# Kernel optimization log

Hardware: AMD Instinct MI355X
Metric: run time of the kernel (lower is better)

Reference implementation:

```python
"""Two layers of a hybrid diffusion / flow-matching backbone over latent tokens with an un-noised context prefix.

Inputs: x (BATCH, SEQ, D_MODEL) latent tokens of a flattened grid (row = t // GRID_W, col = t % GRID_W);
c (BATCH, D_MODEL) per-sample conditioning vector; ctx (BATCH, CTX_LEN, D_MODEL) context tokens;
c_ctx (D_MODEL,) learned constant modulation vector for context tokens; per-layer weights stacked on a
leading DEPTH axis. Output: latent stream (BATCH, SEQ, D_MODEL).

Each layer: adaLN-modulated parallel head groups [global GQA | 2-D Fourier | windowed GQA + sink] sharing one
input projection and one output projection, DeepNorm post-LN; then adaLN-modulated expert-choice SwiGLU MoE,
DeepNorm post-LN. Context tokens share all weights, are modulated by c_ctx and read only context tokens.
"""
import jax
import jax.numpy as jnp
from jax import lax

D_MODEL = 1024
BATCH = 8
SEQ = 4096
DEPTH = 2

CTX_LEN = 256
GRID_W = 64
HEAD_DIM = 64
Q_BLOCK = 128
ROPE_BASE = 10000.0
A_HEADS = D_MODEL // (2 * HEAD_DIM)
A_KV_HEADS = 2
B_GROUPS = 4
B_GROUP_DIM = D_MODEL // (4 * B_GROUPS)
C_HEADS = D_MODEL // (4 * HEAD_DIM)
C_KV_HEADS = 2
WINDOW = 128
N_EXPERTS = 16
EC_CAPACITY_FACTOR = 2
EXPERT_FF = 2 * D_MODEL

A_Q = A_HEADS * HEAD_DIM
A_KV = A_KV_HEADS * HEAD_DIM
B_W = B_GROUPS * B_GROUP_DIM
C_Q = C_HEADS * HEAD_DIM
C_KV = C_KV_HEADS * HEAD_DIM
MIX_WIDTH = A_Q + B_W + C_Q
QU_WIDTH = A_Q + C_Q + B_W
IN_WIDTH = QU_WIDTH + 2 * A_KV + 2 * C_KV

LN_EPS = 1e-5
RMS_EPS = 1e-6
NEG_INF = -1e30
DEEPNORM_ALPHA = (2 * DEPTH) ** 0.25
DEEPNORM_BETA = (8 * DEPTH) ** -0.25


def _layer_norm(x):
    xf = x.astype(jnp.float32)
    mu = jnp.mean(xf, -1, keepdims=True)
    var = jnp.mean(jnp.square(xf - mu), -1, keepdims=True)
    return ((xf - mu) * lax.rsqrt(var + LN_EPS)).astype(x.dtype)


def _post_norm(res, g, b):
    return _layer_norm(res) * g + b


def _modulate(x, shift, scale):
    return _layer_norm(x) * (1 + scale) + shift


def _rms_norm(x, g):
    xf = x.astype(jnp.float32)
    y = xf * lax.rsqrt(jnp.mean(jnp.square(xf), -1, keepdims=True) + RMS_EPS)
    return y.astype(x.dtype) * g


def _rope_2d_tables(n_tokens, dtype):
    rows = n_tokens // GRID_W
    row = jnp.repeat(jnp.arange(rows, dtype=jnp.int32), GRID_W)
    col = jnp.tile(jnp.arange(GRID_W, dtype=jnp.int32), rows)
    axis_dim = HEAD_DIM // 2
    inv_freq = ROPE_BASE ** (-jnp.arange(0, axis_dim, 2, dtype=jnp.float32) / axis_dim)
    ang = jnp.stack([row[:, None] * inv_freq, col[:, None] * inv_freq], axis=1)
    return jnp.cos(ang).astype(dtype), jnp.sin(ang).astype(dtype)


def _apply_rope_2d(x, cos, sin):
    b, s, h, dh = x.shape
    xr = x.reshape(b, s, h, 2, 2, dh // 4)
    x1, x2 = xr[..., 0, :], xr[..., 1, :]
    cs, sn = cos[None, :, None], sin[None, :, None]
    out = jnp.stack([x1 * cs - x2 * sn, x2 * cs + x1 * sn], axis=-2)
    return out.reshape(b, s, h, dh)


def _heads(p, n):
    b, t, _ = p.shape
    return p.reshape(b, t, n, HEAD_DIM)


def _group_q(q, n_kv):
    b, t, h, dh = q.shape
    return q.reshape(b, t, n_kv, h // n_kv, dh)


def _split_qu(p):
    return p[..., :A_Q], p[..., A_Q:A_Q + C_Q], p[..., A_Q + C_Q:QU_WIDTH]


def _split_kv(p):
    ka = _heads(p[..., :A_KV], A_KV_HEADS)
    va = _heads(p[..., A_KV:2 * A_KV], A_KV_HEADS)
    kc = _heads(p[..., 2 * A_KV:2 * A_KV + C_KV], C_KV_HEADS)
    vc = _heads(p[..., 2 * A_KV + C_KV:], C_KV_HEADS)
    return ka, va, kc, vc


def _dense_block_attention(q, k, v):
    b, s, hkv, g, dh = q.shape
    nb = s // Q_BLOCK
    qb = jnp.moveaxis(q.reshape(b, nb, Q_BLOCK, hkv, g, dh), 1, 0)
    scale = dh ** -0.5

    def one(qblk):
        sc = jnp.einsum('bqhgd,bkhd->bhgqk', qblk, k).astype(jnp.float32) * scale
        p = jax.nn.softmax(sc, axis=-1).astype(v.dtype)
        return jnp.einsum('bhgqk,bkhd->bqhgd', p, v)

    out = lax.map(one, qb)
    return jnp.moveaxis(out, 0, 1).reshape(b, s, hkv * g * dh)


def _sink_softmax(sc, sink):
    b, hkv, g, qn, _ = sc.shape
    sk = jnp.broadcast_to(sink.astype(jnp.float32)[None, :, :, None, None], (b, hkv, g, qn, 1))
    return jax.nn.softmax(jnp.concatenate([sc, sk], axis=-1), axis=-1)[..., :-1]


def _ctx_sink_attention(q, k, v, sink):
    scale = q.shape[-1] ** -0.5
    sc = jnp.einsum('bqhgd,bkhd->bhgqk', q, k).astype(jnp.float32) * scale
    p = _sink_softmax(sc, sink).astype(v.dtype)
    out = jnp.einsum('bhgqk,bkhd->bqhgd', p, v)
    b, t = q.shape[:2]
    return out.reshape(b, t, -1)


def _window_sink_attention(q, k, v, k_ctx, v_ctx, sink):
    b, s, hkv, g, dh = q.shape
    nb = s // Q_BLOCK
    band = Q_BLOCK + 2 * WINDOW
    pad = ((0, 0), (WINDOW, WINDOW), (0, 0), (0, 0))
    kp, vp = jnp.pad(k, pad), jnp.pad(v, pad)
    qb = jnp.moveaxis(q.reshape(b, nb, Q_BLOCK, hkv, g, dh), 1, 0)
    scale = dh ** -0.5
    q_off = jnp.arange(Q_BLOCK)
    k_off = jnp.arange(band) - WINDOW
    in_window = jnp.abs(k_off[None, :] - q_off[:, None]) <= WINDOW
    ctx_valid = jnp.ones((Q_BLOCK, k_ctx.shape[1]), dtype=bool)

    def one(args):
        qblk, i = args
        start = i * Q_BLOCK
        kb = lax.dynamic_slice_in_dim(kp, start, band, axis=1)
        vb = lax.dynamic_slice_in_dim(vp, start, band, axis=1)
        k_pos = start + k_off
        valid = in_window & ((k_pos >= 0) & (k_pos < s))[None, :]
        mask = jnp.concatenate([ctx_valid, valid], axis=-1)
        kk = jnp.concatenate([k_ctx, kb], axis=1)
        vv = jnp.concatenate([v_ctx, vb], axis=1)
        sc = jnp.einsum('bqhgd,bkhd->bhgqk', qblk, kk).astype(jnp.float32) * scale
        sc = jnp.where(mask, sc, NEG_INF)
        p = _sink_softmax(sc, sink).astype(vv.dtype)
        return jnp.einsum('bhgqk,bkhd->bqhgd', p, vv)

    out = lax.map(one, (qb, jnp.arange(nb)))
    return jnp.moveaxis(out, 0, 1).reshape(b, s, hkv * g * dh)


def _fourier_mix(u, w, bias):
    b, t, _ = u.shape
    ug = u.reshape(b, t, B_GROUPS, B_GROUP_DIM).astype(jnp.float32)
    f = jnp.fft.fft2(ug, axes=(1, 3), norm='ortho').real.astype(u.dtype)
    y = jnp.einsum('btgc,gcd->btgd', f, w) + bias
    return y.reshape(b, t, B_W)


def _mixing(h_lat, h_ctx, w_in, q_norm, k_norm, w_four, b_four, sink, w_out, cos, sin, update_ctx):
    sink = sink.reshape(C_KV_HEADS, C_HEADS // C_KV_HEADS)
    ka_c, va_c, kc_c, vc_c = _split_kv(h_ctx @ w_in[:, QU_WIDTH:])
    ka_c = _rms_norm(ka_c, k_norm)
    p = h_lat @ w_in
    qa, qc, u = _split_qu(p)
    ka, va, kc, vc = _split_kv(p[..., QU_WIDTH:])
    qa = _apply_rope_2d(_rms_norm(_heads(qa, A_HEADS), q_norm), cos, sin)
    ka = _apply_rope_2d(_rms_norm(ka, k_norm), cos, sin)
    qc = _apply_rope_2d(_heads(qc, C_HEADS), cos, sin)
    kc = _apply_rope_2d(kc, cos, sin)
    out_a = _dense_block_attention(_group_q(qa, A_KV_HEADS),
                                   jnp.concatenate([ka_c, ka], axis=1),
                                   jnp.concatenate([va_c, va], axis=1))
    out_b = _fourier_mix(u, w_four, b_four)
    out_c = _window_sink_attention(_group_q(qc, C_KV_HEADS), kc, vc, kc_c, vc_c, sink)
    o_lat = jnp.concatenate([out_a, out_b, out_c], axis=-1) @ w_out
    if not update_ctx:
        return o_lat, None
    qa_c, qc_c, u_c = _split_qu(h_ctx @ w_in[:, :QU_WIDTH])
    qa_c = _rms_norm(_heads(qa_c, A_HEADS), q_norm)
    out_a_c = _dense_block_attention(_group_q(qa_c, A_KV_HEADS), ka_c, va_c)
    out_b_c = _fourier_mix(u_c, w_four, b_four)
    out_c_c = _ctx_sink_attention(_group_q(_heads(qc_c, C_HEADS), C_KV_HEADS), kc_c, vc_c, sink)
    o_ctx = jnp.concatenate([out_a_c, out_b_c, out_c_c], axis=-1) @ w_out
    return o_lat, o_ctx


def _expert_choice_moe(h, w_router, w_gate, w_up, w_down):
    b, t, d = h.shape
    capacity = EC_CAPACITY_FACTOR * t // N_EXPERTS
    logits = jnp.einsum('btd,de->bte', h, w_router).astype(jnp.float32)
    affinity = jax.nn.softmax(logits, axis=-1)
    gate, idx = lax.top_k(jnp.swapaxes(affinity, 1, 2), capacity)
    xg = jax.vmap(lambda hb, ib: hb[ib])(h, idx)
    a = jnp.einsum('becd,edf->becf', xg, w_gate)
    up = jnp.einsum('becd,edf->becf', xg, w_up)
    y = jnp.einsum('becf,efd->becd', jax.nn.silu(a) * up, w_down) * gate[..., None].astype(h.dtype)
    return jax.vmap(lambda ib, yb: jnp.zeros((t, d), yb.dtype).at[ib.reshape(-1)].add(yb.reshape(-1, d)))(idx, y)


def setup_inputs(seed: int = 0) -> dict:
    key = jax.random.key(seed)
    ks = jax.random.split(key, 24)
    D = D_MODEL

    def nrm(k, shape, scale):
        return jax.random.normal(k, shape, jnp.float32) * scale

    return {
        'x': nrm(ks[0], (BATCH, SEQ, D), 1.0),
        'c': nrm(ks[1], (BATCH, D), 1.0),
        'ctx': nrm(ks[2], (BATCH, CTX_LEN, D), 1.0),
        'c_ctx': nrm(ks[3], (D,), 1.0),
        'w_mod': nrm(ks[4], (DEPTH, D, 6 * D), 0.5 * D ** -0.5),
        'b_mod': nrm(ks[5], (DEPTH, 6 * D), 0.02),
        'w_in': nrm(ks[6], (DEPTH, D, IN_WIDTH), D ** -0.5),
        'q_norm_a': 1.0 + nrm(ks[7], (DEPTH, HEAD_DIM), 0.02),
        'k_norm_a': 1.0 + nrm(ks[8], (DEPTH, HEAD_DIM), 0.02),
        'w_fourier': nrm(ks[9], (DEPTH, B_GROUPS, B_GROUP_DIM, B_GROUP_DIM), B_GROUP_DIM ** -0.5),
        'b_fourier': nrm(ks[10], (DEPTH, B_GROUPS, B_GROUP_DIM), 0.02),
        'sink_c': nrm(ks[11], (DEPTH, C_HEADS), 0.5),
        'w_out': nrm(ks[12], (DEPTH, MIX_WIDTH, D), DEEPNORM_BETA * MIX_WIDTH ** -0.5),
        'ln1_g': 1.0 + nrm(ks[13], (DEPTH, D), 0.02),
        'ln1_b': nrm(ks[14], (DEPTH, D), 0.02),
        'w_router': nrm(ks[15], (DEPTH, D, N_EXPERTS), D ** -0.5),
        'w_gate': nrm(ks[16], (DEPTH, N_EXPERTS, D, EXPERT_FF), D ** -0.5),
        'w_up': nrm(ks[17], (DEPTH, N_EXPERTS, D, EXPERT_FF), D ** -0.5),
        'w_down': nrm(ks[18], (DEPTH, N_EXPERTS, EXPERT_FF, D), DEEPNORM_BETA * EXPERT_FF ** -0.5),
        'ln2_g': 1.0 + nrm(ks[19], (DEPTH, D), 0.02),
        'ln2_b': nrm(ks[20], (DEPTH, D), 0.02),
    }


def reference(x, c, ctx, c_ctx, w_mod, b_mod, w_in, q_norm_a, k_norm_a, w_fourier, b_fourier, sink_c,
              w_out, ln1_g, ln1_b, w_router, w_gate, w_up, w_down, ln2_g, ln2_b):
    cos, sin = _rope_2d_tables(x.shape[1], x.dtype)
    silu_c = jax.nn.silu(c)
    silu_cc = jax.nn.silu(c_ctx)
    x_lat, x_ctx = x, ctx
    for layer in range(DEPTH):
        update_ctx = layer < DEPTH - 1
        mod_lat = silu_c @ w_mod[layer] + b_mod[layer]
        mod_ctx = silu_cc @ w_mod[layer] + b_mod[layer]
        sh1, sc1, g1, sh2, sc2, g2 = jnp.split(mod_lat[:, None, :], 6, axis=-1)
        csh1, csc1, cg1, csh2, csc2, cg2 = jnp.split(mod_ctx, 6, axis=-1)
        h_lat = _modulate(x_lat, sh1, sc1)
        h_ctx = _modulate(x_ctx, csh1, csc1)
        o_lat, o_ctx = _mixing(h_lat, h_ctx, w_in[layer], q_norm_a[layer], k_norm_a[layer],
                               w_fourier[layer], b_fourier[layer], sink_c[layer], w_out[layer],
                               cos, sin, update_ctx)
        x_lat = _post_norm(DEEPNORM_ALPHA * x_lat + g1 * o_lat, ln1_g[layer], ln1_b[layer])
        y_lat = _expert_choice_moe(_modulate(x_lat, sh2, sc2), w_router[layer], w_gate[layer],
                                   w_up[layer], w_down[layer])
        x_lat = _post_norm(DEEPNORM_ALPHA * x_lat + g2 * y_lat, ln2_g[layer], ln2_b[layer])
        if update_ctx:
            x_ctx = _post_norm(DEEPNORM_ALPHA * x_ctx + cg1 * o_ctx, ln1_g[layer], ln1_b[layer])
            y_ctx = _expert_choice_moe(_modulate(x_ctx, csh2, csc2), w_router[layer], w_gate[layer],
                                       w_up[layer], w_down[layer])
            x_ctx = _post_norm(DEEPNORM_ALPHA * x_ctx + cg2 * y_ctx, ln2_g[layer], ln2_b[layer])
    return x_lat
```

## Files before the change

### kernel.hip

```cpp
#include <hip/hip_runtime.h>
#include <hip/hip_cooperative_groups.h>
#include <cstdio>
namespace cg = cooperative_groups;

#ifndef ONE_LAUNCH
#define ONE_LAUNCH 1
#endif

#define DI __device__ __forceinline__
typedef unsigned short bfraw;
using bf16x8 = __attribute__((ext_vector_type(8))) short;
using f32x4 = __attribute__((ext_vector_type(4))) float;

constexpr int NB = 8, SEQ = 4096, DM = 1024, CTX = 256;
constexpr int NT = NB * SEQ, NCT = NB * CTX;
constexpr int NPROJ = 1792;
constexpr int KS = CTX + SEQ;
constexpr int NE = 16, FF = 2048;
constexpr int CAP = 512, CAPC = 32;
constexpr float ALPHA = 1.41421356237f;
constexpr float LOG2E = 1.44269504089f;
constexpr int NPHASE = 18;
constexpr int NTHR = 512;
constexpr int NWAVE = NTHR / 64;
constexpr int LDS_BYTES = 131072;

constexpr size_t al(size_t x) { return (x + 255) & ~size_t(255); }
constexpr size_t O_MOD = 0;
constexpr size_t O_ROPE = al(O_MOD + 2 * 9 * 6144 * 4);
constexpr size_t O_CTR = al(O_ROPE + 2 * 1024 * 4);
constexpr size_t O_WINT = al(O_CTR + 64 * 4);
constexpr size_t O_WOUTT = al(O_WINT + 2ull * NPROJ * 1024 * 2);
constexpr size_t O_DFT = al(O_WOUTT + 2ull * 1024 * 1024 * 2);
constexpr size_t O_DFTC = al(O_DFT + 4096ull * 8192 * 2);
constexpr size_t O_WGU = al(O_DFTC + 256ull * 512 * 2);
constexpr size_t O_WD = al(O_WGU + 16ull * 4096 * 1024 * 2);
constexpr size_t O_X1 = al(O_WD + 16ull * 1024 * 2048 * 2);
constexpr size_t O_X1C = al(O_X1 + (size_t)NT * 1024 * 4);
constexpr size_t O_H = al(O_X1C + (size_t)NCT * 1024 * 4);
constexpr size_t O_HC = al(O_H + (size_t)NT * 1024 * 2);
constexpr size_t O_AFF = al(O_HC + (size_t)NCT * 1024 * 2);
constexpr size_t O_AFFC = al(O_AFF + 8ull * 16 * 4096 * 4);
constexpr size_t O_IDX = al(O_AFFC + 8ull * 16 * 256 * 4);
constexpr size_t O_GATE = al(O_IDX + 16ull * 8 * 512 * 4);
constexpr size_t O_SLOT = al(O_GATE + 16ull * 8 * 512 * 4);
constexpr size_t O_IDXC = al(O_SLOT + 8ull * 4096 * 16 * 2);
constexpr size_t O_GATEC = al(O_IDXC + 16ull * 8 * 32 * 4);
constexpr size_t O_SLOTC = al(O_GATEC + 16ull * 8 * 32 * 4);
constexpr size_t O_Y = al(O_SLOTC + 8ull * 256 * 16 * 2);
constexpr size_t O_YC = al(O_Y + 65536ull * 1024 * 2);
constexpr size_t O_ACTC = al(O_YC + 4096ull * 1024 * 2);
constexpr size_t O_R = al(O_ACTC + 4096ull * 2048 * 2);
constexpr size_t O_ACT = O_R;
constexpr size_t O_QA = O_R;
constexpr size_t O_QC = al(O_QA + (size_t)NT * 512 * 2);
constexpr size_t O_KA = al(O_QC + (size_t)NT * 256 * 2);
constexpr size_t O_VAT = al(O_KA + 8ull * 2 * KS * 64 * 2);
constexpr size_t O_KC = al(O_VAT + 8ull * 2 * KS * 64 * 2);
constexpr size_t O_VCT = al(O_KC + 8ull * 2 * KS * 64 * 2);
constexpr size_t O_VTF = al(O_VCT + 8ull * 2 * KS * 64 * 2);
constexpr size_t O_MIX = al(O_VTF + 8ull * 256 * 8192 * 2);
constexpr size_t O_QAC = al(O_MIX + (size_t)NT * 1024 * 2);
constexpr size_t O_QCC = al(O_QAC + (size_t)NCT * 512 * 2);
constexpr size_t O_VTFC = al(O_QCC + (size_t)NCT * 256 * 2);
constexpr size_t O_MIXC = al(O_VTFC + 8ull * 256 * 512 * 2);
constexpr size_t O_REND = al(O_MIXC + (size_t)NCT * 1024 * 2);
constexpr size_t O_END = O_R + 65536ull * 2048 * 2;
static_assert(O_REND <= O_END, "mixer buffers must fit in the ACT region");
static_assert(O_END <= 1073741824ull, "workspace too large");

struct Params {
  const float *x, *c, *ctx, *c_ctx, *w_mod, *b_mod, *w_in, *q_norm, *k_norm, *w_four, *b_four, *sink, *w_out,
      *ln1_g, *ln1_b, *w_router, *w_gate, *w_up, *w_down, *ln2_g, *ln2_b;
  float* out;
  char* ws;
  int ph_lo, ph_hi;
};

typedef __bf16 hwbf2 __attribute__((ext_vector_type(2)));
typedef float hwf2 __attribute__((ext_vector_type(2)));
DI unsigned pack2(float a, float b) {
  hwf2 f = {a, b};
  return __builtin_bit_cast(unsigned, __builtin_convertvector(f, hwbf2));
}
DI bfraw f2bf(float x) { return (bfraw)(pack2(x, 0.f) & 0xffffu); }
DI float bflo(unsigned u) { return __uint_as_float(u << 16); }
DI float bfhi(unsigned u) { return __uint_as_float(u & 0xffff0000u); }
DI float wsum(float v) {
#pragma unroll
  for (int o = 32; o; o >>= 1) v += __shfl_xor(v, o);
  return v;
}
DI void glds16(const void* g, char* l) {
  __builtin_amdgcn_global_load_lds((const unsigned*)g, (unsigned*)l, 16, 0, 0);
}
DI void wait_vm0() { asm volatile("s_waitcnt vmcnt(0)" ::: "memory"); }
DI f32x4 mfma16(bf16x8 a, bf16x8 b, f32x4 c) { return __builtin_amdgcn_mfma_f32_16x16x32_bf16(a, b, c, 0, 0, 0); }

DI int next_item(unsigned* ctr, int* s_item, int tid) {
  __syncthreads();
  if (tid == 0) *s_item = (int)atomicAdd(ctr, 1u);
  __syncthreads();
  return *s_item;
}

DI void gemm_stage(const bfraw* a0, const bfraw* a1, const bfraw* b0, const bfraw* b1, int k0, char* st, int tid) {
  glds16(a0 + k0, st + tid * 16);
  glds16(a1 + k0, st + (NTHR + tid) * 16);
  glds16(b0 + k0, st + 16384 + tid * 16);
  glds16(b1 + k0, st + 16384 + (NTHR + tid) * 16);
}

template <bool SWAP, class Epi>
DI void gemm_tile(const bfraw* a0, const bfraw* a1, const bfraw* b0, const bfraw* b1, int K, char* lds, int tid, Epi epi) {
  asm volatile("" : "+v"(tid));
  const int w = tid >> 6, lane = tid & 63, wr = w >> 2, wc = w & 3, fr = lane & 15, fq = lane >> 4;
  f32x4 acc[8][4];
#pragma unroll
  for (int m = 0; m < 8; ++m)
#pragma unroll
    for (int n = 0; n < 4; ++n) acc[m][n] = f32x4{0.f, 0.f, 0.f, 0.f};
  const int ns = K >> 5;
  __syncthreads();
  gemm_stage(a0, a1, b0, b1, 0, lds, tid);
  gemm_stage(a0, a1, b0, b1, 32, lds + 32768, tid);
  gemm_stage(a0, a1, b0, b1, 64, lds + 65536, tid);
  asm volatile("s_waitcnt vmcnt(8)" ::: "memory");
  __builtin_amdgcn_s_barrier();
  asm volatile("" ::: "memory");
  const int aoff = (wr * 128 + fr) * 64 + fq * 16;
  const int boff = 16384 + (wc * 64 + fr) * 64 + fq * 16;
#pragma unroll 1
  for (int j = 0; j < ns; ++j) {
    const char* st = lds + (j & 3) * 32768;
    bf16x8 bfr[4], af[8];
#pragma unroll
    for (int n = 0; n < 4; ++n) bfr[n] = *(const bf16x8*)(st + boff + n * 1024);
#pragma unroll
    for (int m = 0; m < 8; ++m) af[m] = *(const bf16x8*)(st + aoff + m * 1024);
    if (j + 1 < ns) {
      if (j + 2 < ns) asm volatile("s_waitcnt vmcnt(4)" ::: "memory");
      else asm volatile("s_waitcnt vmcnt(0)" ::: "memory");
      __builtin_amdgcn_s_barrier();
      asm volatile("" ::: "memory");
      if (j + 3 < ns) gemm_stage(a0, a1, b0, b1, (j + 3) * 32, lds + ((j + 3) & 3) * 32768, tid);
    }
#pragma unroll
    for (int m = 0; m < 8; ++m)
#pragma unroll
      for (int n = 0; n < 4; ++n) acc[m][n] = SWAP ? mfma16(bfr[n], af[m], acc[m][n]) : mfma16(af[m], bfr[n], acc[m][n]);
  }
  epi(acc, wr, wc, fr, fq);
}

DI void attn_stage(const bfraw* Kp, const bfraw* VTp, int ldv, int tile, char* st, int tid) {
  const int slot0 = tile * 64;
  const int h = tid >> 8, r = (tid & 255) >> 2, c8 = (tid & 3) * 8;
  glds16(Kp + (long)(slot0 + r) * 64 + h * 32 + c8, st + tid * 16);
  glds16(VTp + (long)r * ldv + slot0 + h * 32 + c8, st + 8192 + tid * 16);
}

template <bool WINDOW>
DI void attn_item(const bfraw* Qp, int qstride, const bfraw* Kp, const bfraw* VTp, int ldv, int n1, int tlo, int n2,
                  int qpos0, bool has_sink, float sink_l2, bfraw* Op, int ostride, char* lds, int tid) {
  asm volatile("" : "+v"(tid));
  const int w = tid >> 6, lane = tid & 63, fr = lane & 15, fq = lane >> 4;
  const float scale_l2 = 0.125f * LOG2E;
  bf16x8 qf[2][2];
#pragma unroll
  for (int n = 0; n < 2; ++n)
#pragma unroll
    for (int sd = 0; sd < 2; ++sd)
      qf[n][sd] = *(const bf16x8*)(Qp + (long)(w * 32 + n * 16 + fr) * qstride + sd * 32 + fq * 8);
  float m_run[2], l_run[2];
  f32x4 o[4][2];
#pragma unroll
  for (int n = 0; n < 2; ++n) {
    m_run[n] = has_sink ? sink_l2 : -1e30f;
    l_run[n] = (has_sink && fq == 0) ? 1.f : 0.f;
#pragma unroll
    for (int md = 0; md < 4; ++md) o[md][n] = f32x4{0.f, 0.f, 0.f, 0.f};
  }
  const int nt = n1 + n2;
  __syncthreads();
  attn_stage(Kp, VTp, ldv, (0 < n1) ? 0 : tlo, lds, tid);
#pragma unroll 1
  for (int it = 0; it < nt; ++it) {
    wait_vm0();
    __syncthreads();
    if (it + 1 < nt) {
      const int nx = it + 1;
      attn_stage(Kp, VTp, ldv, (nx < n1) ? nx : tlo + (nx - n1), lds + (nx & 1) * 16384, tid);
    }
    const char* sK = lds + (it & 1) * 16384;
    const char* sV = sK + 8192;
    f32x4 s[4][2];
#pragma unroll
    for (int m = 0; m < 4; ++m)
#pragma unroll
      for (int n = 0; n < 2; ++n) s[m][n] = f32x4{0.f, 0.f, 0.f, 0.f};
#pragma unroll
    for (int sd = 0; sd < 2; ++sd) {
#pragma unroll
      for (int m = 0; m < 4; ++m) {
        const int krow = (m >> 1) * 32 + (fr >> 2) * 8 + (m & 1) * 4 + (fr & 3);
        bf16x8 kf = *(const bf16x8*)(sK + sd * 4096 + krow * 64 + fq * 16);
#pragma unroll
        for (int n = 0; n < 2; ++n) s[m][n] = mfma16(kf, qf[n][sd], s[m][n]);
      }
    }
    const int tile = (it < n1) ? it : tlo + (it - n1);
    const bool domask = WINDOW && (it >= n1);
#pragma unroll
    for (int n = 0; n < 2; ++n) {
      if (domask) {
        const int qpos = qpos0 + w * 32 + n * 16 + fr;
#pragma unroll
        for (int m = 0; m < 4; ++m)
#pragma unroll
          for (int j = 0; j < 4; ++j) {
            const int kpos = tile * 64 - CTX + (m >> 1) * 32 + fq * 8 + (m & 1) * 4 + j;
            const int d = qpos - kpos;
            if (d > 128 || d < -128) s[m][n][j] = -1e30f;
          }
      }
      float mx = -1e30f;
#pragma unroll
      for (int m = 0; m < 4; ++m) {
        mx = fmaxf(mx, fmaxf(s[m][n][0], s[m][n][1]));
        mx = fmaxf(mx, fmaxf(s[m][n][2], s[m][n][3]));
      }
      mx = fmaxf(mx, __shfl_xor(mx, 16));
      mx = fmaxf(mx, __shfl_xor(mx, 32));
      const float mxs = mx * scale_l2;
      const bool need = mxs > m_run[n] + 8.f;
      if (__any(need)) {
        const float m_new = need ? mxs : m_run[n];
        const float alpha = __builtin_amdgcn_exp2f(m_run[n] - m_new);
        m_run[n] = m_new;
        l_run[n] *= alpha;
#pragma unroll
        for (int md = 0; md < 4; ++md) {
          o[md][n][0] *= alpha; o[md][n][1] *= alpha; o[md][n][2] *= alpha; o[md][n][3] *= alpha;
        }
      }
      const float nm = -m_run[n];
      float ls = 0.f;
#pragma unroll
      for (int m = 0; m < 4; ++m)
#pragma unroll
        for (int j = 0; j < 4; ++j) {
          const float p = __builtin_amdgcn_exp2f(__builtin_fmaf(s[m][n][j], scale_l2, nm));
          s[m][n][j] = p;
          ls += p;
        }
      l_run[n] += ls;
    }
#pragma unroll
    for (int ks = 0; ks < 2; ++ks) {
      bf16x8 pf[2];
#pragma unroll
      for (int n = 0; n < 2; ++n) {
        const unsigned u0 = pack2(s[2 * ks][n][0], s[2 * ks][n][1]);
        const unsigned u1 = pack2(s[2 * ks][n][2], s[2 * ks][n][3]);
        const unsigned u2 = pack2(s[2 * ks + 1][n][0], s[2 * ks + 1][n][1]);
        const unsigned u3 = pack2(s[2 * ks + 1][n][2], s[2 * ks + 1][n][3]);
        const uint4 uu = make_uint4(u0, u1, u2, u3);
        pf[n] = __builtin_bit_cast(bf16x8, uu);
      }
#pragma unroll
      for (int md = 0; md < 4; ++md) {
        bf16x8 vf = *(const bf16x8*)(sV + ks * 4096 + (md * 16 + fr) * 64 + fq * 16);
#pragma unroll
        for (int n = 0; n < 2; ++n) o[md][n] = mfma16(vf, pf[n], o[md][n]);
      }
    }
  }
#pragma unroll
  for (int n = 0; n < 2; ++n) {
    float l = l_run[n];
    l += __shfl_xor(l, 16);
    l += __shfl_xor(l, 32);
    const float inv = 1.f / l;
    bfraw* orow = Op + (long)(w * 32 + n * 16 + fr) * ostride;
#pragma unroll
    for (int md = 0; md < 4; ++md) {
      uint2 st;
      st.x = pack2(o[md][n][0] * inv, o[md][n][1] * inv);
      st.y = pack2(o[md][n][2] * inv, o[md][n][3] * inv);
      *(uint2*)(orow + md * 16 + fq * 4) = st;
    }
  }
}

DI void xpose_tile(const float* src, long ld_src, bfraw* dst, long ld_dst, int mode, char* lds, int tid) {
  float(*t)[65] = (float(*)[65])lds;
  __syncthreads();
  {
    const int c = tid & 63, r0 = tid >> 6;
#pragma unroll 4
    for (int rr = r0; rr < 64; rr += NWAVE) t[rr][c] = src[(long)rr * ld_src + c];
  }
  __syncthreads();
  {
    const int k8 = (tid & 7) * 8, nn = tid >> 3;
    uint4 v;
    v.x = pack2(t[k8 + 0][nn], t[k8 + 1][nn]);
    v.y = pack2(t[k8 + 2][nn], t[k8 + 3][nn]);
    v.z = pack2(t[k8 + 4][nn], t[k8 + 5][nn]);
    v.w = pack2(t[k8 + 6][nn], t[k8 + 7][nn]);
    const int row = (mode == 0) ? nn : ((nn >> 4) * 32 + (mode == 2 ? 16 : 0) + (nn & 15));
    *(uint4*)(dst + (long)row * ld_dst + k8) = v;
  }
}

DI void xpose256(const float* src, long ld_src, bfraw* dst, long ld_dst, int mode, char* lds, int tid) {
  const int w = tid >> 6, lane = tid & 63;
  float4 v[8];
#pragma unroll
  for (int i = 0; i < 8; ++i) {
    const int k = 2 * (w + 8 * (i >> 1)) + (i & 1);
    v[i] = *(const float4*)(src + (long)k * ld_src + lane * 4);
  }
  __syncthreads();
#pragma unroll
  for (int i2 = 0; i2 < 4; ++i2) {
    const int k = 2 * (w + 8 * i2);
    char* base = lds + (lane * 4) * 136 + k * 2;
    *(unsigned*)(base + 0 * 136) = pack2(v[2 * i2].x, v[2 * i2 + 1].x);
    *(unsigned*)(base + 1 * 136) = pack2(v[2 * i2].y, v[2 * i2 + 1].y);
    *(unsigned*)(base + 2 * 136) = pack2(v[2 * i2].z, v[2 * i2 + 1].z);
    *(unsigned*)(base + 3 * 136) = pack2(v[2 * i2].w, v[2 * i2 + 1].w);
  }
  __syncthreads();
#pragma unroll
  for (int q = 0; q < 4; ++q) {
    const int c = tid + NTHR * q;
    const int n = c >> 3, k8 = (c & 7) * 8;
    const uint2 lo = *(const uint2*)(lds + n * 136 + k8 * 2);
    const uint2 hi = *(const uint2*)(lds + n * 136 + k8 * 2 + 8);
    const int row = (mode == 0) ? n : ((n >> 4) * 32 + (mode == 2 ? 16 : 0) + (n & 15));
    *(uint4*)(dst + (long)row * ld_dst + k8) = make_uint4(lo.x, lo.y, hi.x, hi.y);
  }
}

constexpr int N_EXPCONV = 4096 + 2048;
DI void expconv_item(const Params& p, int layer, int item, char* lds, int tid) {
  bfraw* WGU = (bfraw*)(p.ws + O_WGU);
  bfraw* WD = (bfraw*)(p.ws + O_WD);
  if (item < 4096) {
    const int type = item & 1;
    int r = item >> 1;
    const int nt = r & 7; r >>= 3;
    const int kt = r & 15; const int e = r >> 4;
    const float* src = (type ? p.w_up : p.w_gate) + ((long)(layer * NE + e) * DM + kt * 64) * FF + nt * 256;
    bfraw* dst = WGU + ((long)e * 4096 + nt * 512) * DM + kt * 64;
    xpose256(src, FF, dst, DM, 1 + type, lds, tid);
  } else {
    int r = item - 4096;
    const int nt = r & 3; r >>= 2;
    const int kt = r & 31; const int e = r >> 5;
    const float* src = p.w_down + ((long)(layer * NE + e) * FF + kt * 64) * DM + nt * 256;
    bfraw* dst = WD + ((long)e * DM + nt * 256) * FF + kt * 64;
    xpose256(src, DM, dst, FF, 0, lds, tid);
  }
}

DI void prep_mod_item(const Params& p, int item, char* lds, int tid) {
  const int layer = item / 96, chunk = item % 96;
  float* sc = (float*)lds;
  float* red = (float*)(lds + 36864);
  __syncthreads();
  for (int idx = tid; idx < 9 * 1024; idx += NTHR) {
    const int r = idx >> 10, k = idx & 1023;
    const float v = (r < 8) ? p.c[r * 1024 + k] : p.c_ctx[k];
    sc[idx] = v / (1.f + __expf(-v));
  }
  __syncthreads();
  const int w = tid >> 6, lane = tid & 63;
  const int col = chunk * 64 + lane;
  float acc[9];
#pragma unroll
  for (int r = 0; r < 9; ++r) acc[r] = 0.f;
  const float* wp = p.w_mod + ((long)layer * 1024 + w * 128) * 6144 + col;
#pragma unroll 4
  for (int k = 0; k < 128; ++k) {
    const float wv = wp[(long)k * 6144];
#pragma unroll
    for (int r = 0; r < 9; ++r) acc[r] += sc[r * 1024 + w * 128 + k] * wv;
  }
#pragma unroll
  for (int r = 0; r < 9; ++r) red[(w * 9 + r) * 64 + lane] = acc[r];
  __syncthreads();
  float* MOD = (float*)(p.ws + O_MOD);
  for (int idx = tid; idx < 9 * 64; idx += NTHR) {
    const int r = idx >> 6, l = idx & 63;
    float s = p.b_mod[layer * 6144 + chunk * 64 + l];
#pragma unroll
    for (int ww = 0; ww < NWAVE; ++ww) s += red[(ww * 9 + r) * 64 + l];
    MOD[(layer * 9 + r) * 6144 + chunk * 64 + l] = s;
  }
}

DI void prep_four_item(const Params& p, int item, char* lds, int tid) {
  const int layer = item >> 6, g = (item >> 4) & 3, kt = item & 15;
  float* G = (float*)lds;
  float(*Wt)[65] = (float(*)[65])(lds + 32768);
  float* ctab = (float*)(lds + 32768 + 64 * 65 * 4);
  __syncthreads();
  const float* wg = p.w_four + (long)(layer * 4 + g) * 4096;
  for (int idx = tid; idx < 4096; idx += NTHR) Wt[idx >> 6][idx & 63] = wg[idx];
  if (tid < 64) {
    float sn, cs;
    sincospif((float)tid / 32.f, &sn, &cs);
    ctab[tid] = cs;
    ctab[64 + tid] = sn;
  }
  __syncthreads();
  for (int o = tid; o < 4096; o += NTHR) {
    const int c = o >> 6, d = o & 63;
    float s1 = 0.f, s2 = 0.f;
#pragma unroll 4
    for (int c2 = 0; c2 < 64; ++c2) {
      const int a = (c * c2) & 63;
      const float wv = Wt[c2][d];
      s1 += ctab[a] * wv;
      s2 += ctab[64 + a] * wv;
    }
    G[o] = s1;
    G[4096 + o] = s2;
  }
  __syncthreads();
  const float* wi = p.w_in + ((long)layer * 1024 + kt * 64) * 1536 + 768 + g * 64;
  for (int idx = tid; idx < 4096; idx += NTHR) Wt[idx >> 6][idx & 63] = wi[(long)(idx >> 6) * 1536 + (idx & 63)];
  __syncthreads();
  bfraw* WINT = (bfraw*)(p.ws + O_WINT) + (long)layer * NPROJ * 1024;
  for (int o = tid; o < 64 * 128; o += NTHR) {
    const int kk = o & 63, dcol = o >> 6;
    const float* Gs = G + (dcol >> 6) * 4096 + (dcol & 63);
    float s = 0.f;
#pragma unroll 4
    for (int c = 0; c < 64; ++c) s += Wt[kk][c] * Gs[c * 64];
    const int row = (dcol < 64) ? (768 + g * 64 + dcol) : (1024 + g * 64 + (dcol - 64));
    WINT[(long)row * 1024 + kt * 64 + kk] = f2bf(s);
  }
}

constexpr int P0_MOD = 192, P0_FOUR = 128, P0_ROPE = 1, P0_DFTC = 256, P0_DFT = 4096, P0_WIN = 2 * 16 * 24, P0_WOUT = 2 * 16 * 16;
constexpr int P0_TOTAL = P0_MOD + P0_FOUR + P0_ROPE + P0_DFTC + P0_DFT + P0_WIN + P0_WOUT + N_EXPCONV;

DI void phase_prep(const Params& p, char* lds, int tid) {
  if (blockIdx.x == 0 && tid < 64) ((unsigned*)(p.ws + O_CTR))[tid] = 0u;
  for (int item = blockIdx.x; item < P0_TOTAL; item += gridDim.x) {
    int it = item;
    if (it < P0_MOD) { prep_mod_item(p, it, lds, tid); continue; }
    it -= P0_MOD;
    if (it < P0_FOUR) { prep_four_item(p, it, lds, tid); continue; }
    it -= P0_FOUR;
    if (it < P0_ROPE) {
      float* rope = (float*)(p.ws + O_ROPE);
      for (int idx = tid; idx < 1024; idx += NTHR) {
        const int pos = idx >> 4, f = idx & 15;
        const float inv_freq = powf(10000.f, -(float)f / 16.f);
        const float ang = (float)pos * inv_freq;
        rope[idx] = cosf(ang);
        rope[1024 + idx] = sinf(ang);
      }
      continue;
    }
    it -= P0_ROPE;
    if (it < P0_DFTC) {
      bfraw* D = (bfraw*)(p.ws + O_DFTC) + (long)it * 512;
      for (int k = tid; k < 512; k += NTHR) {
        const int kk = k & 255;
        float sn, cs;
        sincospif((float)((it * kk) & 255) / 128.f, &sn, &cs);
        D[k] = f2bf(k < 256 ? cs : -sn);
      }
      continue;
    }
    it -= P0_DFTC;
    if (it < P0_DFT) {
      bfraw* D = (bfraw*)(p.ws + O_DFT) + (long)it * 8192;
      for (int ch = tid; ch < 4096; ch += NTHR) {
        const int k = ch * 2, kk = k & 4095;
        float sn0, cs0, sn1, cs1;
        sincospif((float)((it * kk) & 4095) / 2048.f, &sn0, &cs0);
        sincospif((float)((it * (kk + 1)) & 4095) / 2048.f, &sn1, &cs1);
        *(unsigned*)(D + k) = (k < 4096) ? pack2(cs0, cs1) : pack2(-sn0, -sn1);
      }
      continue;
    }
    it -= P0_DFT;
    if (it < P0_WIN) {
      const int layer = it / 384, r = it % 384, kt = r / 24, nt = r % 24;
      if (nt >= 12 && nt < 16) continue;
      const int col = nt * 64;
      int drow;
      if (col < 768) drow = col;
      else if (col < 1152) drow = col + 256;
      else if (col < 1280) drow = col + 384;
      else if (col < 1408) drow = col + 128;
      else drow = col + 256;
      const float* src = p.w_in + ((long)layer * 1024 + kt * 64) * 1536 + col;
      bfraw* dst = (bfraw*)(p.ws + O_WINT) + ((long)layer * NPROJ + drow) * 1024 + kt * 64;
      xpose_tile(src, 1536, dst, 1024, 0, lds, tid);
      continue;
    }
    it -= P0_WIN;
    if (it < P0_WOUT) {
      const int layer = it >> 8, r = it & 255, kt = r >> 4, nt = r & 15;
      const float* src = p.w_out + ((long)layer * 1024 + kt * 64) * 1024 + nt * 64;
      bfraw* dst = (bfraw*)(p.ws + O_WOUTT) + ((long)layer * 1024 + nt * 64) * 1024 + kt * 64;
      xpose_tile(src, 1024, dst, 1024, 0, lds, tid);
      continue;
    }
    it -= P0_WOUT;
    expconv_item(p, 0, it, lds, tid);
  }
}

DI void ln_stats(const float v[16], float& mean, float& rstd) {
  float s = 0.f;
#pragma unroll
  for (int i = 0; i < 16; ++i) s += v[i];
  mean = wsum(s) * (1.f / 1024.f);
  float q = 0.f;
#pragma unroll
  for (int i = 0; i < 16; ++i) { const float d = v[i] - mean; q += d * d; }
  rstd = rsqrtf(wsum(q) * (1.f / 1024.f) + 1e-5f);
}
DI void load_row16(const float* src, int lane, float v[16]) {
#pragma unroll
  for (int i = 0; i < 4; ++i) {
    const float4 t = *(const float4*)(src + i * 256 + lane * 4);
    v[i * 4 + 0] = t.x; v[i * 4 + 1] = t.y; v[i * 4 + 2] = t.z; v[i * 4 + 3] = t.w;
  }
}
DI void store_row16(float* dst, int lane, const float v[16]) {
#pragma unroll
  for (int i = 0; i < 4; ++i) *(float4*)(dst + i * 256 + lane * 4) = make_float4(v[i * 4], v[i * 4 + 1], v[i * 4 + 2], v[i * 4 + 3]);
}
DI void store_row16_bf(bfraw* dst, int lane, const float v[16]) {
#pragma unroll
  for (int i = 0; i < 4; ++i) {
    uint2 st;
    st.x = pack2(v[i * 4], v[i * 4 + 1]);
    st.y = pack2(v[i * 4 + 2], v[i * 4 + 3]);
    *(uint2*)(dst + i * 256 + lane * 4) = st;
  }
}
DI void modulate16(float v[16], const float* sh, const float* sc, int lane) {
  float mean, rstd;
  ln_stats(v, mean, rstd);
  float a[16], b[16];
  load_row16(sh, lane, a);
  load_row16(sc, lane, b);
#pragma unroll
  for (int i = 0; i < 16; ++i) v[i] = (v[i] - mean) * rstd * (1.f + b[i]) + a[i];
}
DI void postnorm16(float v[16], const float* g, const float* bb, int lane) {
  float mean, rstd;
  ln_stats(v, mean, rstd);
  float a[16], b[16];
  load_row16(g, lane, a);
  load_row16(bb, lane, b);
#pragma unroll
  for (int i = 0; i < 16; ++i) v[i] = (v[i] - mean) * rstd * a[i] + b[i];
}

DI void phase_lnmod0(const Params& p, int tid) {
  const int w = tid >> 6, lane = tid & 63;
  const float* MOD = (const float*)(p.ws + O_MOD);
  for (int row = blockIdx.x * NWAVE + w; row < NT + NCT; row += gridDim.x * NWAVE) {
    float v[16];
    if (row < NT) {
      load_row16(p.x + (long)row * 1024, lane, v);
      const float* mr = MOD + (0 * 9 + row / SEQ) * 6144;
      modulate16(v, mr, mr + 1024, lane);
      store_row16_bf((bfraw*)(p.ws + O_H) + (long)row * 1024, lane, v);
    } else {
      const int rc = row - NT;
      load_row16(p.ctx + (long)rc * 1024, lane, v);
      const float* mr = MOD + (0 * 9 + 8) * 6144;
      modulate16(v, mr, mr + 1024, lane);
      store_row16_bf((bfraw*)(p.ws + O_HC) + (long)rc * 1024, lane, v);
    }
  }
}

DI void proj_item(const Params& p, int layer, bool is_ctx, int rt, int ct, char* lds, int tid) {
  const int T = is_ctx ? CTX : SEQ;
  const bfraw* Hs = (const bfraw*)(p.ws + (is_ctx ? O_HC : O_H));
  const bfraw* W = (const bfraw*)(p.ws + O_WINT) + (long)layer * NPROJ * 1024;
  const int r0 = tid >> 2, c8 = (tid & 3) * 8;
  const bfraw* a0 = Hs + (long)(rt * 256 + r0) * 1024 + c8;
  const bfraw* a1 = a0 + 128 * 1024;
  const bfraw* b0 = W + (long)(ct * 256 + r0) * 1024 + c8;
  const bfraw* b1 = b0 + 128 * 1024;
  char* ws = p.ws;
  if (ct <= 2 || ct == 5) {
    const float* rope = (const float*)(ws + O_ROPE);
    gemm_tile<true>(a0, a1, b0, b1, 1024, lds, tid, [&](f32x4 (&acc)[8][4], int wr, int wc, int fr, int fq) {
      const int rowbase = rt * 256 + wr * 128;
      const int b = rowbase / T;
      const int tbase = rowbase - b * T;
      const bool donorm = (ct < 2) || (ct == 5 && wc < 2);
      const float* gn = ((ct < 2) ? p.q_norm : p.k_norm) + layer * 64;
      bfraw* dst;
      long rstride;
      if (ct < 2) { dst = (bfraw*)(ws + (is_ctx ? O_QAC : O_QA)) + ((long)rowbase * 8 + (ct * 4 + wc)) * 64; rstride = 512; }
      else if (ct == 2) { dst = (bfraw*)(ws + (is_ctx ? O_QCC : O_QC)) + ((long)rowbase * 4 + wc) * 64; rstride = 256; }
      else {
        const int slot0 = is_ctx ? tbase : CTX + tbase;
        dst = (bfraw*)(ws + (wc < 2 ? O_KA : O_KC)) + ((long)(b * 2 + (wc & 1)) * KS + slot0) * 64; rstride = 64;
      }
#pragma unroll
      for (int m = 0; m < 8; ++m) {
        const int rl = m * 16 + fr;
        float rs = 1.f;
        if (donorm) {
          float ss = 0.f;
#pragma unroll
          for (int n = 0; n < 4; ++n)
#pragma unroll
            for (int j = 0; j < 4; ++j) ss += acc[m][n][j] * acc[m][n][j];
          ss += __shfl_xor(ss, 16);
          ss += __shfl_xor(ss, 32);
          rs = rsqrtf(ss * (1.f / 64.f) + 1e-6f);
        }
        float xv[4][4];
        const float* gp = gn;
        asm volatile("" : "+s"(gp));
#pragma unroll
        for (int n = 0; n < 4; ++n) {
          if (donorm) {
            const float4 t = *(const float4*)(gp + n * 16 + fq * 4);
            xv[n][0] = acc[m][n][0] * rs * t.x; xv[n][1] = acc[m][n][1] * rs * t.y;
            xv[n][2] = acc[m][n][2] * rs * t.z; xv[n][3] = acc[m][n][3] * rs * t.w;
          } else {
            xv[n][0] = acc[m][n][0]; xv[n][1] = acc[m][n][1]; xv[n][2] = acc[m][n][2]; xv[n][3] = acc[m][n][3];
          }
        }
        if (!is_ctx) {
          const int t = tbase + rl;
          const int pr = t >> 6, pc = t & 63;
          const float4 c0 = *(const float4*)(rope + pr * 16 + fq * 4), s0 = *(const float4*)(rope + 1024 + pr * 16 + fq * 4);
          const float4 c1 = *(const float4*)(rope + pc * 16 + fq * 4), s1 = *(const float4*)(rope + 1024 + pc * 16 + fq * 4);
          const float c0a[4] = {c0.x, c0.y, c0.z, c0.w}, s0a[4] = {s0.x, s0.y, s0.z, s0.w};
          const float c1a[4] = {c1.x, c1.y, c1.z, c1.w}, s1a[4] = {s1.x, s1.y, s1.z, s1.w};
#pragma unroll
          for (int j = 0; j < 4; ++j) {
            const float y0 = xv[0][j] * c0a[j] - xv[1][j] * s0a[j], y1 = xv[1][j] * c0a[j] + xv[0][j] * s0a[j];
            const float y2 = xv[2][j] * c1a[j] - xv[3][j] * s1a[j], y3 = xv[3][j] * c1a[j] + xv[2][j] * s1a[j];
            xv[0][j] = y0; xv[1][j] = y1; xv[2][j] = y2; xv[3][j] = y3;
          }
        }
        bfraw* d = dst + (long)rl * rstride + fq * 4;
#pragma unroll
        for (int n = 0; n < 4; ++n) {
          uint2 st;
          st.x = pack2(xv[n][0], xv[n][1]);
          st.y = pack2(xv[n][2], xv[n][3]);
          *(uint2*)(d + n * 16) = st;
        }
      }
    });
  } else {
    gemm_tile<false>(a0, a1, b0, b1, 1024, lds, tid, [&](f32x4 (&acc)[8][4], int wr, int wc, int fr, int fq) {
      const int rowbase = rt * 256 + wr * 128;
      const int b = rowbase / T;
      const int tbase = rowbase - b * T;
      bfraw* dst;
      long cstride;
      if (ct == 6) {
        const int slot0 = is_ctx ? tbase : CTX + tbase;
        dst = (bfraw*)(ws + (wc < 2 ? O_VAT : O_VCT)) + (long)(b * 2 + (wc & 1)) * 64 * KS + slot0;
        cstride = KS;
      } else {
        const int ncol0 = wc * 64;
        const int koff = (ct == 4) ? T : 0;
        if (is_ctx) { dst = (bfraw*)(ws + O_VTFC) + ((long)b * 256 + ncol0) * 512 + koff + tbase; cstride = 512; }
        else { dst = (bfraw*)(ws + O_VTF) + ((long)b * 256 + ncol0) * 8192 + koff + tbase; cstride = 8192; }
      }
#pragma unroll
      for (int m = 0; m < 8; ++m)
#pragma unroll
        for (int n = 0; n < 4; ++n) {
          uint2 st;
          st.x = pack2(acc[m][n][0], acc[m][n][1]);
          st.y = pack2(acc[m][n][2], acc[m][n][3]);
          *(uint2*)(dst + (long)(n * 16 + fr) * cstride + m * 16 + fq * 4) = st;
        }
    });
  }
}

DI void phase_proj(const Params& p, int layer, unsigned* ctr, int* s_item, char* lds, int tid) {
  const int n_lat = 128 * 7;
  const int nct_ctx = (layer == 0) ? 7 : 2;
  const int n_ctx = 8 * nct_ctx;
  for (;;) {
    const int item = next_item(ctr, s_item, tid);
    if (item >= n_lat + n_ctx) break;
    if (item < n_lat) proj_item(p, layer, false, item / 7, item % 7, lds, tid);
    else {
      const int r = item - n_lat;
      const int rt = r / nct_ctx, ct = (layer == 0) ? (r % nct_ctx) : (5 + r % nct_ctx);
      proj_item(p, layer, true, rt, ct, lds, tid);
    }
  }
}

DI void four_item(const Params& p, int layer, bool is_ctx, int b, int rt, char* lds, int tid) {
  const int T = is_ctx ? CTX : SEQ;
  const int K = 2 * T;
  const bfraw* A = (const bfraw*)(p.ws + (is_ctx ? O_DFTC : O_DFT));
  const bfraw* Bt = (const bfraw*)(p.ws + (is_ctx ? O_VTFC : O_VTF)) + (long)b * 256 * K;
  const int r0 = tid >> 2, c8 = (tid & 3) * 8;
  const bfraw* a0 = A + (long)(rt * 256 + r0) * K + c8;
  const bfraw* a1 = a0 + 128l * K;
  const bfraw* b0 = Bt + (long)r0 * K + c8;
  const bfraw* b1 = b0 + 128l * K;
  bfraw* MIX = (bfraw*)(p.ws + (is_ctx ? O_MIXC : O_MIX)) + (long)b * T * 1024;
  const float scale = is_ctx ? (1.f / 128.f) : (1.f / 512.f);
  const float* bias = p.b_four + layer * 256;
  gemm_tile<true>(a0, a1, b0, b1, K, lds, tid, [&](f32x4 (&acc)[8][4], int wr, int wc, int fr, int fq) {
#pragma unroll
    for (int n = 0; n < 4; ++n) {
      const int ncol = wc * 64 + n * 16 + fq * 4;
      const float4 bv = *(const float4*)(bias + ncol);
#pragma unroll
      for (int m = 0; m < 8; ++m) {
        const int t = rt * 256 + wr * 128 + m * 16 + fr;
        uint2 st;
        st.x = pack2(acc[m][n][0] * scale + bv.x, acc[m][n][1] * scale + bv.y);
        st.y = pack2(acc[m][n][2] * scale + bv.z, acc[m][n][3] * scale + bv.w);
        *(uint2*)(MIX + (long)t * 1024 + 512 + ncol) = st;
      }
    }
  });
}

DI void phase_mix(const Params& p, int layer, unsigned* ctr, int* s_item, char* lds, int tid) {
  char* ws = p.ws;
  const int nF = 128, nA = 1024, nC = 512;
  const int nFc = (layer == 0) ? 8 : 0, nAc = (layer == 0) ? 64 : 0, nCc = (layer == 0) ? 32 : 0;
  const int total = nF + nA + nC + nFc + nAc + nCc;
  for (;;) {
    const int item = next_item(ctr, s_item, tid);
    if (item >= total) break;
    int it = item;
    if (it < nF) { four_item(p, layer, false, it >> 4, it & 15, lds, tid); continue; }
    it -= nF;
    if (it >= nA + nC && it < nA + nC + nFc) { four_item(p, layer, true, it - nA - nC, 0, lds, tid); continue; }
    int kind, b, h, qb;
    if (it < nA) { kind = 0; b = it >> 7; h = (it >> 4) & 7; qb = it & 15; }
    else if (it < nA + nC) { it -= nA; kind = 1; b = it >> 6; h = (it >> 4) & 3; qb = it & 15; }
    else {
      it -= nA + nC + nFc;
      if (it < nAc) { kind = 2; b = it >> 3; h = it & 7; qb = 0; }
      else { it -= nAc; kind = 3; b = it >> 2; h = it & 3; qb = 0; }
    }
    const bool isA = (kind == 0 || kind == 2), isctx = (kind >= 2);
    const int nh = isA ? 8 : 4;
    const int kvh = isA ? (h >> 2) : (h >> 1);
    const int T = isctx ? CTX : SEQ;
    const long tok0 = (long)b * T + qb * 256;
    const bfraw* Qp = (const bfraw*)(ws + (isA ? (isctx ? O_QAC : O_QA) : (isctx ? O_QCC : O_QC))) + (tok0 * nh + h) * 64;
    const bfraw* Kp = (const bfraw*)(ws + (isA ? O_KA : O_KC)) + (long)(b * 2 + kvh) * KS * 64;
    const bfraw* Vp = (const bfraw*)(ws + (isA ? O_VAT : O_VCT)) + (long)(b * 2 + kvh) * 64 * KS;
    bfraw* Op = (bfraw*)(ws + (isctx ? O_MIXC : O_MIX)) + tok0 * 1024 + (isA ? 0 : 768) + h * 64;
    const float sk = isA ? 0.f : p.sink[layer * 4 + h] * LOG2E;
    if (kind == 1) {
      const int q0 = qb * 256;
      const int lo = (q0 - 128 < 0) ? 0 : q0 - 128;
      const int hi = (q0 + 384 > SEQ) ? SEQ : q0 + 384;
      attn_item<true>(Qp, 256, Kp, Vp, KS, CTX / 64, (CTX + lo) / 64, (hi - lo) / 64, q0, true, sk, Op, 1024, lds, tid);
    } else {
      attn_item<false>(Qp, nh * 64, Kp, Vp, KS, (kind == 0) ? KS / 64 : CTX / 64, 0, 0, 0, !isA, sk, Op, 1024, lds, tid);
    }
  }
}

DI void phase_outproj(const Params& p, int layer, unsigned* ctr, int* s_item, char* lds, int tid) {
  const int n_lat = 128 * 4, n_ctx = (layer == 0) ? 8 * 4 : 0;
  const bfraw* W = (const bfraw*)(p.ws + O_WOUTT) + (long)layer * 1024 * 1024;
  const float* MOD = (const float*)(p.ws + O_MOD);
  for (;;) {
    const int item = next_item(ctr, s_item, tid);
    if (item >= n_lat + n_ctx) break;
    const bool is_ctx = item >= n_lat;
    const int r = is_ctx ? item - n_lat : item;
    const int rt = r >> 2, ct = r & 3;
    const int T = is_ctx ? CTX : SEQ;
    const bfraw* A = (const bfraw*)(p.ws + (is_ctx ? O_MIXC : O_MIX));
    const float* xin = is_ctx ? p.ctx : (layer == 0 ? p.x : p.out);
    float* X1 = (float*)(p.ws + (is_ctx ? O_X1C : O_X1));
    const int r0 = tid >> 2, c8 = (tid & 3) * 8;
    const bfraw* a0 = A + (long)(rt * 256 + r0) * 1024 + c8;
    const bfraw* a1 = a0 + 128 * 1024;
    const bfraw* b0 = W + (long)(ct * 256 + r0) * 1024 + c8;
    const bfraw* b1 = b0 + 128 * 1024;
    gemm_tile<true>(a0, a1, b0, b1, 1024, lds, tid, [&](f32x4 (&acc)[8][4], int wr, int wc, int fr, int fq) {
      const int rowbase = rt * 256 + wr * 128;
      const int b = is_ctx ? 8 : rowbase / T;
      const float* g1 = MOD + (layer * 9 + b) * 6144 + 2048;
#pragma unroll
      for (int n = 0; n < 4; ++n) {
        const int col = ct * 256 + wc * 64 + n * 16 + fq * 4;
        const float4 gv = *(const float4*)(g1 + col);
#pragma unroll
        for (int m = 0; m < 8; ++m) {
          const long idx = (long)(rowbase + m * 16 + fr) * 1024 + col;
          const float4 xv = *(const float4*)(xin + idx);
          float4 o;
          o.x = ALPHA * xv.x + gv.x * acc[m][n][0];
          o.y = ALPHA * xv.y + gv.y * acc[m][n][1];
          o.z = ALPHA * xv.z + gv.z * acc[m][n][2];
          o.w = ALPHA * xv.w + gv.w * acc[m][n][3];
          *(float4*)(X1 + idx) = o;
        }
      }
    });
  }
}

DI void phase_row(const Params& p, int layer, char* lds, int tid) {
  const int w = tid >> 6, lane = tid & 63;
  float* wrl = (float*)lds;
  __syncthreads();
  {
    const float* wr = p.w_router + (long)layer * 1024 * 16;
    for (int idx = tid; idx < 16384; idx += NTHR) wrl[(idx & 15) * 1024 + (idx >> 4)] = wr[idx];
  }
  __syncthreads();
  const float* MOD = (const float*)(p.ws + O_MOD);
  const int nrows = NT + ((layer == 0) ? NCT : 0);
  for (int row = blockIdx.x * NWAVE + w; row < nrows; row += gridDim.x * NWAVE) {
    const bool is_ctx = row >= NT;
    const int rr = is_ctx ? row - NT : row;
    float* X1 = (float*)(p.ws + (is_ctx ? O_X1C : O_X1)) + (long)rr * 1024;
    bfraw* Hd = (bfraw*)(p.ws + (is_ctx ? O_HC : O_H)) + (long)rr * 1024;
    const int T = is_ctx ? CTX : SEQ;
    const int b = rr / T, t = rr - b * T;
    const float* mr = MOD + (layer * 9 + (is_ctx ? 8 : b)) * 6144;
    float v[16];
    load_row16(X1, lane, v);
    postnorm16(v, p.ln1_g + layer * 1024, p.ln1_b + layer * 1024, lane);
    store_row16(X1, lane, v);
    modulate16(v, mr + 3072, mr + 4096, lane);
    store_row16_bf(Hd, lane, v);
    float mylg = -1e30f;
#pragma unroll 2
    for (int e = 0; e < 16; ++e) {
      float s = 0.f;
#pragma unroll
      for (int i = 0; i < 4; ++i) {
        const float4 wv = *(const float4*)(wrl + e * 1024 + i * 256 + lane * 4);
        s += v[i * 4] * wv.x + v[i * 4 + 1] * wv.y + v[i * 4 + 2] * wv.z + v[i * 4 + 3] * wv.w;
      }
      s = wsum(s);
      if (lane == e) mylg = s;
    }
    float mx = mylg;
    mx = fmaxf(mx, __shfl_xor(mx, 1)); mx = fmaxf(mx, __shfl_xor(mx, 2));
    mx = fmaxf(mx, __shfl_xor(mx, 4)); mx = fmaxf(mx, __shfl_xor(mx, 8));
    const float ex = __expf(mylg - mx);
    float den = ex;
    den += __shfl_xor(den, 1); den += __shfl_xor(den, 2); den += __shfl_xor(den, 4); den += __shfl_xor(den, 8);
    const float mine = ex / den;
    if (lane < 16) {
      float* AFF = (float*)(p.ws + (is_ctx ? O_AFFC : O_AFF));
      AFF[((long)b * 16 + lane) * T + t] = mine;
    }
  }
}

DI void topk_item(const Params& p, bool is_ctx, int b, int e, char* lds, int tid) {
  const int T = is_ctx ? CTX : SEQ, cap = is_ctx ? CAPC : CAP;
  unsigned* hist = (unsigned*)lds;
  unsigned* sel = hist + 256;
  unsigned* wtot = hist + 264;
  const unsigned* AFF = (const unsigned*)(p.ws + (is_ctx ? O_AFFC : O_AFF)) + ((long)b * 16 + e) * T;
  const int lane = tid & 63, w = tid >> 6;
  const bool have = tid * 8 < T;
  unsigned v[8];
  if (have) {
    const uint4 t0 = *(const uint4*)(AFF + tid * 8), t1 = *(const uint4*)(AFF + tid * 8 + 4);
    v[0] = t0.x; v[1] = t0.y; v[2] = t0.z; v[3] = t0.w; v[4] = t1.x; v[5] = t1.y; v[6] = t1.z; v[7] = t1.w;
  } else {
#pragma unroll
    for (int i = 0; i < 8; ++i) v[i] = 0u;
  }
  unsigned prefix = 0u, kk = (unsigned)cap;
#pragma unroll 1
  for (int pass = 3; pass >= 0; --pass) {
    __syncthreads();
    if (tid < 256) hist[tid] = 0u;
    __syncthreads();
    if (have) {
#pragma unroll
      for (int i = 0; i < 8; ++i) {
        const bool match = (pass == 3) ? true : ((v[i] >> (8 * (pass + 1))) == prefix);
        if (match) atomicAdd(&hist[(v[i] >> (8 * pass)) & 255u], 1u);
      }
    }
    __syncthreads();
    if (tid < 256) {
      unsigned sfx = 0u;
      for (int d = tid + 1; d < 256; ++d) sfx += hist[d];
      const unsigned me = hist[tid];
      if (sfx < kk && sfx + me >= kk) { sel[0] = (unsigned)tid; sel[1] = kk - sfx; }
    }
    __syncthreads();
    prefix = (prefix << 8) | sel[0];
    kk = sel[1];
  }
  const unsigned thr = prefix;
  unsigned cg = 0u, ce = 0u;
  if (have) {
#pragma unroll
    for (int i = 0; i < 8; ++i) { cg += (v[i] > thr); ce += (v[i] == thr); }
  }
  unsigned pk = cg | (ce << 16);
  unsigned inc = pk;
#pragma unroll
  for (int o = 1; o < 64; o <<= 1) {
    const unsigned t = __shfl_up(inc, o);
    if (lane >= o) inc += t;
  }
  __syncthreads();
  if (lane == 63) wtot[w] = inc;
  __syncthreads();
  unsigned base = 0u, total = 0u;
#pragma unroll
  for (int ww = 0; ww < NWAVE; ++ww) { const unsigned t = wtot[ww]; if (ww < w) base += t; total += t; }
  const unsigned excl = base + inc - pk;
  unsigned pos_g = excl & 0xffffu, pos_e = excl >> 16;
  const unsigned n_gt = total & 0xffffu;
  if (have) {
    short* SLOT = (short*)(p.ws + (is_ctx ? O_SLOTC : O_SLOT));
    int* IDX = (int*)(p.ws + (is_ctx ? O_IDXC : O_IDX));
    float* GATE = (float*)(p.ws + (is_ctx ? O_GATEC : O_GATE));
#pragma unroll
    for (int i = 0; i < 8; ++i) {
      const int idx = tid * 8 + i;
      int slot = -1;
      if (v[i] > thr) { slot = (int)pos_g; ++pos_g; }
      else if (v[i] == thr) { if (pos_e < kk) slot = (int)(n_gt + pos_e); ++pos_e; }
      if (slot >= 0) {
        const int prow = (e * 8 + b) * cap + slot;
        IDX[prow] = idx;
        GATE[prow] = __uint_as_float(v[i]);
      }
      SLOT[((long)b * T + idx) * 16 + e] = (short)slot;
    }
  }
}

DI void phase_topk(const Params& p, int layer, char* lds, int tid) {
  const int n_lat = 128, n_ctx = (layer == 0) ? 128 : 0, n_conv = (layer == 1) ? N_EXPCONV : 0;
  for (int item = blockIdx.x; item < n_lat + n_ctx + n_conv; item += gridDim.x) {
    int it = item;
    if (it < n_lat) { topk_item(p, false, it >> 4, it & 15, lds, tid); continue; }
    it -= n_lat;
    if (it < n_ctx) { topk_item(p, true, it >> 4, it & 15, lds, tid); continue; }
    it -= n_ctx;
    expconv_item(p, 1, it, lds, tid);
  }
}

DI void phase_moe1(const Params& p, int layer, unsigned* ctr, int* s_item, char* lds, int tid) {
  const bfraw* WGU = (const bfraw*)(p.ws + O_WGU);
  const int n_lat = 16 * 16 * 16, n_ctx = (layer == 0) ? 16 * 16 : 0;
  for (;;) {
    const int item = next_item(ctr, s_item, tid);
    if (item >= n_lat + n_ctx) break;
    const bool is_ctx = item >= n_lat;
    const int r = is_ctx ? item - n_lat : item;
    const int RT = is_ctx ? 1 : 16;
    const int cap = is_ctx ? CAPC : CAP, T = is_ctx ? CTX : SEQ;
    const int e = r / (16 * RT), rem = r % (16 * RT), ct = rem / RT, rt = rem % RT;
    const int* IDX = (const int*)(p.ws + (is_ctx ? O_IDXC : O_IDX));
    const bfraw* Hs = (const bfraw*)(p.ws + (is_ctx ? O_HC : O_H));
    bfraw* ACT = (bfraw*)(p.ws + (is_ctx ? O_ACTC : O_ACT));
    const int r0 = tid >> 2, c8 = (tid & 3) * 8;
    const int l0 = rt * 256 + r0, l1 = l0 + 128;
    const int tok0 = IDX[e * 8 * cap + l0], tok1 = IDX[e * 8 * cap + l1];
    const bfraw* a0 = Hs + ((long)(l0 / cap) * T + tok0) * 1024 + c8;
    const bfraw* a1 = Hs + ((long)(l1 / cap) * T + tok1) * 1024 + c8;
    const bfraw* b0 = WGU + ((long)e * 4096 + ct * 256 + r0) * 1024 + c8;
    const bfraw* b1 = b0 + 128 * 1024;
    const long prow0 = (long)e * 8 * cap + rt * 256;
    gemm_tile<true>(a0, a1, b0, b1, 1024, lds, tid, [&](f32x4 (&acc)[8][4], int wr, int wc, int fr, int fq) {
#pragma unroll
      for (int m = 0; m < 8; ++m)
#pragma unroll
        for (int q = 0; q < 2; ++q) {
          const int f = ct * 128 + wc * 32 + q * 16 + fq * 4;
          float sv[4];
#pragma unroll
          for (int j = 0; j < 4; ++j) {
            const float g = acc[m][2 * q][j], u = acc[m][2 * q + 1][j];
            sv[j] = g / (1.f + __expf(-g)) * u;
          }
          uint2 st;
          st.x = pack2(sv[0], sv[1]);
          st.y = pack2(sv[2], sv[3]);
          *(uint2*)(ACT + (prow0 + wr * 128 + m * 16 + fr) * FF + f) = st;
        }
    });
  }
}

DI void phase_moe2(const Params& p, int layer, unsigned* ctr, int* s_item, char* lds, int tid) {
  const bfraw* WD = (const bfraw*)(p.ws + O_WD);
  const int n_lat = 16 * 4 * 16, n_ctx = (layer == 0) ? 16 * 4 : 0;
  for (;;) {
    const int item = next_item(ctr, s_item, tid);
    if (item >= n_lat + n_ctx) break;
    const bool is_ctx = item >= n_lat;
    const int r = is_ctx ? item - n_lat : item;
    const int RT = is_ctx ? 1 : 16;
    const int cap = is_ctx ? CAPC : CAP;
    const int e = r / (4 * RT), rem = r % (4 * RT), ct = rem / RT, rt = rem % RT;
    const bfraw* ACT = (const bfraw*)(p.ws + (is_ctx ? O_ACTC : O_ACT));
    bfraw* Y = (bfraw*)(p.ws + (is_ctx ? O_YC : O_Y));
    const int r0 = tid >> 2, c8 = (tid & 3) * 8;
    const long prow0 = (long)e * 8 * cap + rt * 256;
    const bfraw* a0 = ACT + (prow0 + r0) * FF + c8;
    const bfraw* a1 = a0 + 128 * FF;
    const bfraw* b0 = WD + ((long)e * 1024 + ct * 256 + r0) * FF + c8;
    const bfraw* b1 = b0 + 128 * FF;
    gemm_tile<true>(a0, a1, b0, b1, FF, lds, tid, [&](f32x4 (&acc)[8][4], int wr, int wc, int fr, int fq) {
#pragma unroll
      for (int m = 0; m < 8; ++m)
#pragma unroll
        for (int n = 0; n < 4; ++n) {
          const int col = ct * 256 + wc * 64 + n * 16 + fq * 4;
          uint2 st;
          st.x = pack2(acc[m][n][0], acc[m][n][1]);
          st.y = pack2(acc[m][n][2], acc[m][n][3]);
          *(uint2*)(Y + (prow0 + wr * 128 + m * 16 + fr) * 1024 + col) = st;
        }
    });
  }
}

DI void phase_combine(const Params& p, int layer, int tid) {
  const int w = tid >> 6, lane = tid & 63;
  const float* MOD = (const float*)(p.ws + O_MOD);
  const int nrows = NT + ((layer == 0) ? NCT : 0);
  for (int row = blockIdx.x * NWAVE + w; row < nrows; row += gridDim.x * NWAVE) {
    const bool is_ctx = row >= NT;
    const int rr = is_ctx ? row - NT : row;
    const int T = is_ctx ? CTX : SEQ, cap = is_ctx ? CAPC : CAP;
    const int b = rr / T;
    const float* X1 = (const float*)(p.ws + (is_ctx ? O_X1C : O_X1)) + (long)rr * 1024;
    const short* SLOT = (const short*)(p.ws + (is_ctx ? O_SLOTC : O_SLOT)) + (long)rr * 16;
    const float* GATE = (const float*)(p.ws + (is_ctx ? O_GATEC : O_GATE));
    const bfraw* Y = (const bfraw*)(p.ws + (is_ctx ? O_YC : O_Y));
    const float* mr = MOD + (layer * 9 + (is_ctx ? 8 : b)) * 6144;
    float y[16];
#pragma unroll
    for (int i = 0; i < 16; ++i) y[i] = 0.f;
    for (int e = 0; e < 16; ++e) {
      const int s = SLOT[e];
      if (s >= 0) {
        const long prow = (long)(e * 8 + b) * cap + s;
        const float g = GATE[prow];
        const bfraw* yr = Y + prow * 1024;
#pragma unroll
        for (int i = 0; i < 4; ++i) {
          const uint2 u = *(const uint2*)(yr + i * 256 + lane * 4);
          y[i * 4 + 0] += g * bflo(u.x); y[i * 4 + 1] += g * bfhi(u.x);
          y[i * 4 + 2] += g * bflo(u.y); y[i * 4 + 3] += g * bfhi(u.y);
        }
      }
    }
    float v[16], g2[16];
    load_row16(X1, lane, v);
    load_row16(mr + 5120, lane, g2);
#pragma unroll
    for (int i = 0; i < 16; ++i) v[i] = ALPHA * v[i] + g2[i] * y[i];
    postnorm16(v, p.ln2_g + layer * 1024, p.ln2_b + layer * 1024, lane);
    if (!is_ctx) store_row16(p.out + (long)rr * 1024, lane, v);
    if (layer == 0) {
      const float* mn = MOD + (1 * 9 + (is_ctx ? 8 : b)) * 6144;
      modulate16(v, mn, mn + 1024, lane);
      store_row16_bf((bfraw*)(p.ws + (is_ctx ? O_HC : O_H)) + (long)rr * 1024, lane, v);
    }
  }
}

#ifndef DUP_MASK
#define DUP_MASK 0
#endif
DI void run_phase(const Params& p, int ph, unsigned* ctr, int* s_item, char* smem, int tid) {
  if (ph == 0) phase_prep(p, smem, tid);
  else if (ph == 1) phase_lnmod0(p, tid);
  else {
    const int layer = (ph - 2) >> 3, sub = (ph - 2) & 7;
    switch (sub) {
      case 0: phase_proj(p, layer, ctr, s_item, smem, tid); break;
      case 1: phase_mix(p, layer, ctr, s_item, smem, tid); break;
      case 2: phase_outproj(p, layer, ctr, s_item, smem, tid); break;
      case 3: phase_row(p, layer, smem, tid); break;
      case 4: phase_topk(p, layer, smem, tid); break;
      case 5: phase_moe1(p, layer, ctr, s_item, smem, tid); break;
      case 6: phase_moe2(p, layer, ctr, s_item, smem, tid); break;
      default: phase_combine(p, layer, tid); break;
    }
  }
}

__global__ void __launch_bounds__(NTHR) fwd_kernel(Params p) {
  extern __shared__ __attribute__((aligned(16))) char smem[];
  __shared__ int s_item;
  const int wave_id = __builtin_amdgcn_readfirstlane((int)(threadIdx.x >> 6));
  for (int ph = p.ph_lo; ph < p.ph_hi; ++ph) {
    if (ph > p.ph_lo) cg::this_grid().sync();
    int tid;
    asm volatile("v_mbcnt_lo_u32_b32 %0, -1, 0\n\tv_mbcnt_hi_u32_b32 %0, -1, %0" : "=v"(tid));
    tid += wave_id * 64;
    unsigned* ctr = (unsigned*)(p.ws + O_CTR) + ph;
    run_phase(p, ph, ctr, &s_item, smem, tid);
#if DUP_MASK
    {
      const int bit = (ph == 0) ? 8 : (ph == 1) ? 9 : ((ph - 2) & 7);
      if ((DUP_MASK >> bit) & 1) {
        cg::this_grid().sync();
        asm volatile("" : "+v"(tid));
        run_phase(p, ph, ctr + 32, &s_item, smem, tid);
      }
    }
#endif
  }
}

extern "C" void kernel_launch(void* const* d_in, const int* in_sizes, int n_in, void* d_out, int out_size, void* d_ws,
                              size_t ws_size, hipStream_t stream) {
  (void)in_sizes; (void)n_in; (void)out_size;
  if (ws_size < O_END) { fprintf(stderr, "kernel_launch: workspace too small (%zu < %zu)\n", ws_size, (size_t)O_END); return; }
  Params p{};
  const float** pp = (const float**)&p;
  for (int i = 0; i < 21; ++i) pp[i] = (const float*)d_in[i];
  p.out = (float*)d_out;
  p.ws = (char*)d_ws;
  static int grid_blocks = 0;
  if (!grid_blocks) {
    int dev = 0, cus = 0, per_cu = 0;
    hipGetDevice(&dev);
    hipDeviceGetAttribute(&cus, hipDeviceAttributeMultiprocessorCount, dev);
    hipFuncSetAttribute((const void*)fwd_kernel, hipFuncAttributeMaxDynamicSharedMemorySize, LDS_BYTES);
    hipOccupancyMaxActiveBlocksPerMultiprocessor(&per_cu, fwd_kernel, NTHR, LDS_BYTES);
    if (per_cu < 1) per_cu = 1;
    if (per_cu > 1) per_cu = 1;
    grid_blocks = cus * per_cu;
  }
#if ONE_LAUNCH
  p.ph_lo = 0; p.ph_hi = NPHASE;
  void* args[] = {&p};
  hipError_t e = hipLaunchCooperativeKernel((void*)fwd_kernel, dim3(grid_blocks), dim3(NTHR), args, LDS_BYTES, stream);
  if (e != hipSuccess) fprintf(stderr, "cooperative launch failed: %s (grid %d)\n", hipGetErrorString(e), grid_blocks);
#else
  for (int ph = 0; ph < NPHASE; ++ph) {
    p.ph_lo = ph; p.ph_hi = ph + 1;
    hipLaunchKernelGGL(fwd_kernel, dim3(grid_blocks), dim3(NTHR), LDS_BYTES, stream, p);
  }
#endif
}
```

Baseline: 5.666 ms.

## Add XCD-hierarchical grid barrier, swizzled LDS, static XCD scheduling and pipelined GEMM loads

Replaces cooperative-groups grid sync with a two-level per-XCD atomic barrier, and switches work distribution to static per-XCD lists or per-XCD atomic counters. The GEMM and attention LDS tiles get XOR-swizzled layouts, only half the waves issue loads, and the next stage's loads are interleaved between MFMA groups. Attention computes the softmax row sum with an MFMA against a ones vector, and the combine phase prefetches the next row. Other changes include a merged double transpose and a faster SiLU. The custom barrier carries timeout and spin-cap fallbacks and raises correctness and hang risk.

```diff
diff --git a/kernel.hip b/kernel.hip
--- a/kernel.hip
+++ b/kernel.hip
@@ -29,9 +29,11 @@
 constexpr size_t O_MOD = 0;
 constexpr size_t O_ROPE = al(O_MOD + 2 * 9 * 6144 * 4);
 constexpr size_t O_CTR = al(O_ROPE + 2 * 1024 * 4);
-constexpr size_t O_WINT = al(O_CTR + 64 * 4);
+constexpr size_t O_BAR = al(O_CTR + 1024 * 4);
+constexpr size_t O_WINT = al(O_BAR + 3456 * 4);
 constexpr size_t O_WOUTT = al(O_WINT + 2ull * NPROJ * 1024 * 2);
 constexpr size_t O_DFT = al(O_WOUTT + 2ull * 1024 * 1024 * 2);
+constexpr size_t O_PSCR = O_DFT + 2ull * 2048 * 4096 * 2;
 constexpr size_t O_DFTC = al(O_DFT + 4096ull * 8192 * 2);
 constexpr size_t O_WGU = al(O_DFTC + 256ull * 512 * 2);
 constexpr size_t O_WD = al(O_WGU + 16ull * 4096 * 1024 * 2);
@@ -97,24 +99,110 @@
 DI void wait_vm0() { asm volatile("s_waitcnt vmcnt(0)" ::: "memory"); }
 DI f32x4 mfma16(bf16x8 a, bf16x8 b, f32x4 c) { return __builtin_amdgcn_mfma_f32_16x16x32_bf16(a, b, c, 0, 0, 0); }
 
-DI int next_item(unsigned* ctr, int* s_item, int tid) {
-  __syncthreads();
-  if (tid == 0) *s_item = (int)atomicAdd(ctr, 1u);
-  __syncthreads();
-  return *s_item;
-}
-
-DI void gemm_stage(const bfraw* a0, const bfraw* a1, const bfraw* b0, const bfraw* b1, int k0, char* st, int tid) {
-  glds16(a0 + k0, st + tid * 16);
-  glds16(a1 + k0, st + (NTHR + tid) * 16);
-  glds16(b0 + k0, st + 16384 + tid * 16);
-  glds16(b1 + k0, st + 16384 + (NTHR + tid) * 16);
-}
-
-template <bool SWAP, class Epi>
-DI void gemm_tile(const bfraw* a0, const bfraw* a1, const bfraw* b0, const bfraw* b1, int K, char* lds, int tid, Epi epi) {
+DI int swz4(int q) { return (-q) & 3; }
+
+struct XQ { int kk; int list; int idx; int wv; };
+DI bool next_item_s(int n_per, int& tid, XQ& q) {
+  if (q.wv < 0) { q.wv = __builtin_amdgcn_readfirstlane(tid >> 6); q.idx = (int)(blockIdx.x >> 3); q.list = (int)(blockIdx.x & 7); }
+  else q.idx += (int)((gridDim.x + 7 - (blockIdx.x & 7)) >> 3);
+  asm volatile("v_mbcnt_lo_u32_b32 %0, -1, 0\n\tv_mbcnt_hi_u32_b32 %0, -1, %0" : "=v"(tid));
+  tid += q.wv * 64;
+  return q.idx < n_per;
+}
+DI bool next_item_x(unsigned* ctr, int n_per, int* s_item, int& tid, XQ& q) {
+  if (q.wv < 0) q.wv = __builtin_amdgcn_readfirstlane(tid >> 6);
+  asm volatile("v_mbcnt_lo_u32_b32 %0, -1, 0\n\tv_mbcnt_hi_u32_b32 %0, -1, %0" : "=v"(tid));
+  tid += q.wv * 64;
+  for (;;) {
+    if (q.kk >= 8) return false;
+    q.list = ((int)(__builtin_amdgcn_s_getreg(20 | (3 << 11)) & 7) + q.kk) & 7;
+    __syncthreads();
+    if (tid == 0) *s_item = (int)atomicAdd(ctr + q.list, 1u);
+    __syncthreads();
+    q.idx = *s_item;
+    if (q.idx < n_per) return true;
+    ++q.kk;
+  }
+}
+
+#define XB_TMO      128
+#define XB_XCNT(j)  (256  + 64 * (j))
+#define XB_XSUB(j)  (1280 + 64 * (j))
+#define XB_XGEN(j)  (2304 + 64 * (j))
+#define XB_TOP      3328
+#define XB_TOPGEN   3392
+#define XCD_BAR_WORDS 3456
+#define XB_SPIN_CAP (1u << 18)
+DI unsigned xb_ld(unsigned* p) { return __hip_atomic_load(p, __ATOMIC_RELAXED, __HIP_MEMORY_SCOPE_AGENT); }
+DI unsigned xb_add(unsigned* p, unsigned v) { return __hip_atomic_fetch_add(p, v, __ATOMIC_RELAXED, __HIP_MEMORY_SCOPE_AGENT); }
+DI unsigned xb_xcc_id() { return (unsigned)__builtin_amdgcn_s_getreg((3 << 11) | 20) & 0xFu; }
+#define XB_SPIN(cond, bar) do { unsigned _sp = 0; while (cond) { __builtin_amdgcn_s_sleep(1); \
+    if ((++_sp & 255u) == 0u) { if (xb_ld(&(bar)[XB_TMO])) break; if (_sp > XB_SPIN_CAP) { atomicAdd(&(bar)[XB_TMO], 1u); break; } } } } while (0)
+
+DI void xcd_barrier_post(unsigned* bar, int tid) {
+  if (tid == 0) (void)xb_add(&bar[XB_XCNT(xb_xcc_id())], 1u);
+}
+DI void xcd_barrier_complete(unsigned* bar, unsigned x, unsigned& nloc, unsigned& nx) {
+  const unsigned G = gridDim.x;
+  unsigned sum, cnt, mine, sp = 0u;
+  for (;;) {
+    sum = 0u; cnt = 0u; mine = 0u;
+#pragma unroll
+    for (unsigned j = 0; j < 16; ++j) { const unsigned c = xb_ld(&bar[XB_XCNT(j)]); sum += c; cnt += (c > 0u) ? 1u : 0u; mine = (j == x) ? c : mine; }
+    if (sum == G) break;
+    __builtin_amdgcn_s_sleep(1);
+    if ((++sp & 255u) == 0u) { if (xb_ld(&bar[XB_TMO])) break; if (sp > XB_SPIN_CAP) { atomicAdd(&bar[XB_TMO], 1u); break; } }
+  }
+  nloc = mine > 0u ? mine : 1u; nx = cnt > 0u ? cnt : 1u;
+}
+DI void xcd_barrier(unsigned* bar, volatile unsigned* st, int tid) {
+  asm volatile("s_waitcnt vmcnt(0)" ::: "memory");
+  __syncthreads();
+  if (tid == 0) {
+    const unsigned x = xb_xcc_id();
+    __builtin_amdgcn_s_waitcnt(0);
+    unsigned nloc = st[0], nx = st[1];
+    if (nloc == 0u) { xcd_barrier_complete(bar, x, nloc, nx); st[0] = nloc; st[1] = nx; }
+    const unsigned old = xb_add(&bar[XB_XSUB(x)], 1u);
+    const unsigned gen = old / nloc;
+    if (old + 1u == (gen + 1u) * nloc) {
+      __builtin_amdgcn_fence(__ATOMIC_RELEASE, "agent");
+      asm volatile("s_waitcnt vmcnt(0)" ::: "memory");
+      const unsigned og = xb_add(&bar[XB_TOP], 1u);
+      const unsigned tg = og / nx;
+      if (og + 1u == (tg + 1u) * nx) xb_add(&bar[XB_TOPGEN], 1u);
+      else XB_SPIN(xb_ld(&bar[XB_TOPGEN]) == tg, bar);
+      __builtin_amdgcn_fence(__ATOMIC_ACQUIRE, "agent");
+      xb_add(&bar[XB_XGEN(x)], 1u);
+      asm volatile("s_waitcnt vmcnt(0)" ::: "memory");
+    } else {
+      XB_SPIN(xb_ld(&bar[XB_XGEN(x)]) == gen, bar);
+      __builtin_amdgcn_fence(__ATOMIC_ACQUIRE, "agent");
+      asm volatile("s_waitcnt vmcnt(0)" ::: "memory");
+    }
+  }
+  __syncthreads();
+}
+
+DI void rows4(const bfraw* base, long ld, int row0, int tid, const bfraw* (&out)[4]) {
+  const int r0 = (tid & 255) >> 2, c8 = ((tid & 3) ^ swz4(tid >> 4)) * 8;
+#pragma unroll
+  for (int i = 0; i < 4; ++i) out[i] = base + (long)(row0 + i * 64 + r0) * ld + c8;
+}
+DI void gemm_stage(const bfraw* const (&ap)[4], const bfraw* const (&bp)[4], int k0, char* st, int tid) {
+  const int t = tid & 255;
+#pragma unroll
+  for (int i = 0; i < 4; ++i) {
+    glds16(ap[i] + k0, st + (i * 256 + t) * 16);
+    glds16(bp[i] + k0, st + 16384 + (i * 256 + t) * 16);
+  }
+}
+
+template <bool SWAP, int VAR = 0, class Epi>
+DI void gemm_tile(const bfraw* const (&ap)[4], const bfraw* const (&bp)[4], int K, char* lds, int tid, Epi epi) {
   asm volatile("" : "+v"(tid));
   const int w = tid >> 6, lane = tid & 63, wr = w >> 2, wc = w & 3, fr = lane & 15, fq = lane >> 4;
+  const bool loader = w < 4;
   f32x4 acc[8][4];
 #pragma unroll
   for (int m = 0; m < 8; ++m)
@@ -122,14 +210,17 @@
     for (int n = 0; n < 4; ++n) acc[m][n] = f32x4{0.f, 0.f, 0.f, 0.f};
   const int ns = K >> 5;
   __syncthreads();
-  gemm_stage(a0, a1, b0, b1, 0, lds, tid);
-  gemm_stage(a0, a1, b0, b1, 32, lds + 32768, tid);
-  gemm_stage(a0, a1, b0, b1, 64, lds + 65536, tid);
-  asm volatile("s_waitcnt vmcnt(8)" ::: "memory");
+  if (loader) {
+    gemm_stage(ap, bp, 0, lds, tid);
+    gemm_stage(ap, bp, 32, lds + 32768, tid);
+    gemm_stage(ap, bp, 64, lds + 65536, tid);
+  }
+  asm volatile("s_waitcnt vmcnt(16)" ::: "memory");
   __builtin_amdgcn_s_barrier();
   asm volatile("" ::: "memory");
-  const int aoff = (wr * 128 + fr) * 64 + fq * 16;
-  const int boff = 16384 + (wc * 64 + fr) * 64 + fq * 16;
+  const int aoff = (wr * 128 + fr) * 64 + (fq ^ swz4(fr >> 2)) * 16;
+  const int boff = 16384 + (wc * 64 + fr) * 64 + (fq ^ swz4(fr >> 2)) * 16;
+  const int t = tid & 255;
 #pragma unroll 1
   for (int j = 0; j < ns; ++j) {
     const char* st = lds + (j & 3) * 32768;
@@ -139,25 +230,38 @@
 #pragma unroll
     for (int m = 0; m < 8; ++m) af[m] = *(const bf16x8*)(st + aoff + m * 1024);
     if (j + 1 < ns) {
-      if (j + 2 < ns) asm volatile("s_waitcnt vmcnt(4)" ::: "memory");
+      if (j + 2 < ns) asm volatile("s_waitcnt vmcnt(8)" ::: "memory");
       else asm volatile("s_waitcnt vmcnt(0)" ::: "memory");
       __builtin_amdgcn_s_barrier();
       asm volatile("" ::: "memory");
-      if (j + 3 < ns) gemm_stage(a0, a1, b0, b1, (j + 3) * 32, lds + ((j + 3) & 3) * 32768, tid);
-    }
-#pragma unroll
-    for (int m = 0; m < 8; ++m)
-#pragma unroll
-      for (int n = 0; n < 4; ++n) acc[m][n] = SWAP ? mfma16(bfr[n], af[m], acc[m][n]) : mfma16(af[m], bfr[n], acc[m][n]);
+    }
+    const bool issue = loader && (j + 3 < ns);
+    char* nst = lds + ((j + 3) & 3) * 32768;
+    const int nk0 = (j + 3) * 32;
+#pragma unroll
+    for (int c = 0; c < 4; ++c) {
+#pragma unroll
+      for (int m = 2 * c; m < 2 * c + 2; ++m)
+#pragma unroll
+        for (int n = 0; n < 4; ++n) acc[m][n] = SWAP ? mfma16(bfr[n], af[m], acc[m][n]) : mfma16(af[m], bfr[n], acc[m][n]);
+      __builtin_amdgcn_sched_barrier(0);
+      if (issue) {
+        glds16(ap[c] + nk0, nst + (c * 256 + t) * 16);
+        glds16(bp[c] + nk0, nst + 16384 + (c * 256 + t) * 16);
+      }
+      __builtin_amdgcn_sched_barrier(0);
+    }
   }
   epi(acc, wr, wc, fr, fq);
 }
 
 DI void attn_stage(const bfraw* Kp, const bfraw* VTp, int ldv, int tile, char* st, int tid) {
   const int slot0 = tile * 64;
-  const int h = tid >> 8, r = (tid & 255) >> 2, c8 = (tid & 3) * 8;
-  glds16(Kp + (long)(slot0 + r) * 64 + h * 32 + c8, st + tid * 16);
-  glds16(VTp + (long)r * ldv + slot0 + h * 32 + c8, st + 8192 + tid * 16);
+  const int h = tid >> 8, r = (tid & 255) >> 2;
+  const int ck = ((tid & 3) ^ swz4(r >> 3)) * 8;
+  const int cv = ((tid & 3) ^ swz4(r >> 2)) * 8;
+  glds16(Kp + (long)(slot0 + r) * 64 + h * 32 + ck, st + tid * 16);
+  glds16(VTp + (long)r * ldv + slot0 + h * 32 + cv, st + 8192 + tid * 16);
 }
 
 template <bool WINDOW>
@@ -172,15 +276,17 @@
 #pragma unroll
     for (int sd = 0; sd < 2; ++sd)
       qf[n][sd] = *(const bf16x8*)(Qp + (long)(w * 32 + n * 16 + fr) * qstride + sd * 32 + fq * 8);
-  float m_run[2], l_run[2];
-  f32x4 o[4][2];
+  float m_run[2];
+  f32x4 o[4][2], ol[2];
 #pragma unroll
   for (int n = 0; n < 2; ++n) {
     m_run[n] = has_sink ? sink_l2 : -1e30f;
-    l_run[n] = (has_sink && fq == 0) ? 1.f : 0.f;
+    const float l0 = has_sink ? 1.f : 0.f;
+    ol[n] = f32x4{l0, l0, l0, l0};
 #pragma unroll
     for (int md = 0; md < 4; ++md) o[md][n] = f32x4{0.f, 0.f, 0.f, 0.f};
   }
+  const bf16x8 ones = bf16x8{(short)0x3F80, (short)0x3F80, (short)0x3F80, (short)0x3F80, (short)0x3F80, (short)0x3F80, (short)0x3F80, (short)0x3F80};
   const int nt = n1 + n2;
   __syncthreads();
   attn_stage(Kp, VTp, ldv, (0 < n1) ? 0 : tlo, lds, tid);
@@ -188,10 +294,9 @@
   for (int it = 0; it < nt; ++it) {
     wait_vm0();
     __syncthreads();
-    if (it + 1 < nt) {
-      const int nx = it + 1;
-      attn_stage(Kp, VTp, ldv, (nx < n1) ? nx : tlo + (nx - n1), lds + (nx & 1) * 16384, tid);
-    }
+    const bool dma_next = it + 1 < nt;
+    const int nx_tile = (it + 1 < n1) ? it + 1 : tlo + (it + 1 - n1);
+    if (dma_next && w < 4) attn_stage(Kp, VTp, ldv, nx_tile, lds + ((it + 1) & 1) * 16384, tid);
     const char* sK = lds + (it & 1) * 16384;
     const char* sV = sK + 8192;
     f32x4 s[4][2];
@@ -204,13 +309,15 @@
 #pragma unroll
       for (int m = 0; m < 4; ++m) {
         const int krow = (m >> 1) * 32 + (fr >> 2) * 8 + (m & 1) * 4 + (fr & 3);
-        bf16x8 kf = *(const bf16x8*)(sK + sd * 4096 + krow * 64 + fq * 16);
+        bf16x8 kf = *(const bf16x8*)(sK + sd * 4096 + krow * 64 + (fq ^ swz4(fr >> 2)) * 16);
 #pragma unroll
         for (int n = 0; n < 2; ++n) s[m][n] = mfma16(kf, qf[n][sd], s[m][n]);
       }
     }
+    if (dma_next && w >= 4) attn_stage(Kp, VTp, ldv, nx_tile, lds + ((it + 1) & 1) * 16384, tid);
     const int tile = (it < n1) ? it : tlo + (it - n1);
     const bool domask = WINDOW && (it >= n1);
+    float mxs2[2];
 #pragma unroll
     for (int n = 0; n < 2; ++n) {
       if (domask) {
@@ -230,31 +337,35 @@
         mx = fmaxf(mx, fmaxf(s[m][n][0], s[m][n][1]));
         mx = fmaxf(mx, fmaxf(s[m][n][2], s[m][n][3]));
       }
-      mx = fmaxf(mx, __shfl_xor(mx, 16));
-      mx = fmaxf(mx, __shfl_xor(mx, 32));
-      const float mxs = mx * scale_l2;
-      const bool need = mxs > m_run[n] + 8.f;
-      if (__any(need)) {
-        const float m_new = need ? mxs : m_run[n];
+      mxs2[n] = mx;
+    }
+    {
+      const float t0 = __shfl_xor(mxs2[0], 16), t1 = __shfl_xor(mxs2[1], 16);
+      mxs2[0] = fmaxf(mxs2[0], t0); mxs2[1] = fmaxf(mxs2[1], t1);
+      const float u0 = __shfl_xor(mxs2[0], 32), u1 = __shfl_xor(mxs2[1], 32);
+      mxs2[0] = fmaxf(mxs2[0], u0) * scale_l2; mxs2[1] = fmaxf(mxs2[1], u1) * scale_l2;
+    }
+    if (__any((mxs2[0] > m_run[0] + 8.f) || (mxs2[1] > m_run[1] + 8.f))) {
+#pragma unroll
+      for (int n = 0; n < 2; ++n) {
+        const bool need = mxs2[n] > m_run[n] + 8.f;
+        const float m_new = need ? mxs2[n] : m_run[n];
         const float alpha = __builtin_amdgcn_exp2f(m_run[n] - m_new);
         m_run[n] = m_new;
-        l_run[n] *= alpha;
+        ol[n][0] *= alpha; ol[n][1] *= alpha; ol[n][2] *= alpha; ol[n][3] *= alpha;
 #pragma unroll
         for (int md = 0; md < 4; ++md) {
           o[md][n][0] *= alpha; o[md][n][1] *= alpha; o[md][n][2] *= alpha; o[md][n][3] *= alpha;
         }
       }
+    }
+#pragma unroll
+    for (int n = 0; n < 2; ++n) {
       const float nm = -m_run[n];
-      float ls = 0.f;
 #pragma unroll
       for (int m = 0; m < 4; ++m)
 #pragma unroll
-        for (int j = 0; j < 4; ++j) {
-          const float p = __builtin_amdgcn_exp2f(__builtin_fmaf(s[m][n][j], scale_l2, nm));
-          s[m][n][j] = p;
-          ls += p;
-        }
-      l_run[n] += ls;
+        for (int j = 0; j < 4; ++j) s[m][n][j] = __builtin_amdgcn_exp2f(__builtin_fmaf(s[m][n][j], scale_l2, nm));
     }
 #pragma unroll
     for (int ks = 0; ks < 2; ++ks) {
@@ -270,18 +381,17 @@
       }
 #pragma unroll
       for (int md = 0; md < 4; ++md) {
-        bf16x8 vf = *(const bf16x8*)(sV + ks * 4096 + (md * 16 + fr) * 64 + fq * 16);
+        bf16x8 vf = *(const bf16x8*)(sV + ks * 4096 + (md * 16 + fr) * 64 + (fq ^ swz4(fr >> 2)) * 16);
 #pragma unroll
         for (int n = 0; n < 2; ++n) o[md][n] = mfma16(vf, pf[n], o[md][n]);
       }
+#pragma unroll
+      for (int n = 0; n < 2; ++n) ol[n] = mfma16(ones, pf[n], ol[n]);
     }
   }
 #pragma unroll
   for (int n = 0; n < 2; ++n) {
-    float l = l_run[n];
-    l += __shfl_xor(l, 16);
-    l += __shfl_xor(l, 32);
-    const float inv = 1.f / l;
+    const float inv = 1.f / ol[n][0];
     bfraw* orow = Op + (long)(w * 32 + n * 16 + fr) * ostride;
 #pragma unroll
     for (int md = 0; md < 4; ++md) {
@@ -314,38 +424,52 @@
   }
 }
 
-DI void xpose256(const float* src, long ld_src, bfraw* dst, long ld_dst, int mode, char* lds, int tid) {
+DI void xpose256x2(const float* s0, long ls0, bfraw* d0, long ld0, int m0,
+                   const float* s1, long ls1, bfraw* d1, long ld1, int m1, bool two, char* lds, int tid) {
   const int w = tid >> 6, lane = tid & 63;
-  float4 v[8];
+  float4 vA[8], vB[8];
 #pragma unroll
   for (int i = 0; i < 8; ++i) {
     const int k = 2 * (w + 8 * (i >> 1)) + (i & 1);
-    v[i] = *(const float4*)(src + (long)k * ld_src + lane * 4);
-  }
-  __syncthreads();
-#pragma unroll
-  for (int i2 = 0; i2 < 4; ++i2) {
-    const int k = 2 * (w + 8 * i2);
-    char* base = lds + (lane * 4) * 136 + k * 2;
-    *(unsigned*)(base + 0 * 136) = pack2(v[2 * i2].x, v[2 * i2 + 1].x);
-    *(unsigned*)(base + 1 * 136) = pack2(v[2 * i2].y, v[2 * i2 + 1].y);
-    *(unsigned*)(base + 2 * 136) = pack2(v[2 * i2].z, v[2 * i2 + 1].z);
-    *(unsigned*)(base + 3 * 136) = pack2(v[2 * i2].w, v[2 * i2 + 1].w);
-  }
-  __syncthreads();
-#pragma unroll
-  for (int q = 0; q < 4; ++q) {
-    const int c = tid + NTHR * q;
-    const int n = c >> 3, k8 = (c & 7) * 8;
-    const uint2 lo = *(const uint2*)(lds + n * 136 + k8 * 2);
-    const uint2 hi = *(const uint2*)(lds + n * 136 + k8 * 2 + 8);
-    const int row = (mode == 0) ? n : ((n >> 4) * 32 + (mode == 2 ? 16 : 0) + (n & 15));
-    *(uint4*)(dst + (long)row * ld_dst + k8) = make_uint4(lo.x, lo.y, hi.x, hi.y);
+    vA[i] = *(const float4*)(s0 + (long)k * ls0 + lane * 4);
+  }
+#pragma unroll
+  for (int i = 0; i < 8; ++i) {
+    const int k = 2 * (w + 8 * (i >> 1)) + (i & 1);
+    vB[i] = *(const float4*)(s1 + (long)k * ls1 + lane * 4);
+  }
+#pragma unroll
+  for (int half = 0; half < 2; ++half) {
+    if (half == 1 && !two) break;
+    __syncthreads();
+#pragma unroll
+    for (int i2 = 0; i2 < 4; ++i2) {
+      const int k = 2 * (w + 8 * i2);
+      char* base = lds + (lane * 4) * 136 + k * 2;
+      const float4 e0 = half ? vB[2 * i2] : vA[2 * i2], e1 = half ? vB[2 * i2 + 1] : vA[2 * i2 + 1];
+      *(unsigned*)(base + 0 * 136) = pack2(e0.x, e1.x);
+      *(unsigned*)(base + 1 * 136) = pack2(e0.y, e1.y);
+      *(unsigned*)(base + 2 * 136) = pack2(e0.z, e1.z);
+      *(unsigned*)(base + 3 * 136) = pack2(e0.w, e1.w);
+    }
+    __syncthreads();
+    bfraw* dst = half ? d1 : d0;
+    const long ld_dst = half ? ld1 : ld0;
+    const int mode = half ? m1 : m0;
+#pragma unroll
+    for (int q = 0; q < 4; ++q) {
+      const int c = tid + NTHR * q;
+      const int n = c >> 3, k8 = (c & 7) * 8;
+      const uint2 lo = *(const uint2*)(lds + n * 136 + k8 * 2);
+      const uint2 hi = *(const uint2*)(lds + n * 136 + k8 * 2 + 8);
+      const int row = (mode == 0) ? n : ((n >> 4) * 32 + (mode == 2 ? 16 : 0) + (n & 15));
+      *(uint4*)(dst + (long)row * ld_dst + k8) = make_uint4(lo.x, lo.y, hi.x, hi.y);
+    }
   }
 }
 
 constexpr int N_EXPCONV = 4096 + 2048;
-DI void expconv_item(const Params& p, int layer, int item, char* lds, int tid) {
+DI void expconv_decode(const Params& p, int layer, int item, const float*& src, long& ld_src, bfraw*& dst, long& ld_dst, int& mode) {
   bfraw* WGU = (bfraw*)(p.ws + O_WGU);
   bfraw* WD = (bfraw*)(p.ws + O_WD);
   if (item < 4096) {
@@ -353,17 +477,25 @@
     int r = item >> 1;
     const int nt = r & 7; r >>= 3;
     const int kt = r & 15; const int e = r >> 4;
-    const float* src = (type ? p.w_up : p.w_gate) + ((long)(layer * NE + e) * DM + kt * 64) * FF + nt * 256;
-    bfraw* dst = WGU + ((long)e * 4096 + nt * 512) * DM + kt * 64;
-    xpose256(src, FF, dst, DM, 1 + type, lds, tid);
+    src = (type ? p.w_up : p.w_gate) + ((long)(layer * NE + e) * DM + kt * 64) * FF + nt * 256;
+    ld_src = FF;
+    dst = WGU + ((long)e * 4096 + nt * 512) * DM + kt * 64;
+    ld_dst = DM; mode = 1 + type;
   } else {
     int r = item - 4096;
     const int nt = r & 3; r >>= 2;
     const int kt = r & 31; const int e = r >> 5;
-    const float* src = p.w_down + ((long)(layer * NE + e) * FF + kt * 64) * DM + nt * 256;
-    bfraw* dst = WD + ((long)e * DM + nt * 256) * FF + kt * 64;
-    xpose256(src, DM, dst, FF, 0, lds, tid);
-  }
+    src = p.w_down + ((long)(layer * NE + e) * FF + kt * 64) * DM + nt * 256;
+    ld_src = DM;
+    dst = WD + ((long)e * DM + nt * 256) * FF + kt * 64;
+    ld_dst = FF; mode = 0;
+  }
+}
+DI void expconv_pair(const Params& p, int layer, int i0, int i1, char* lds, int tid) {
+  const float *s0, *s1; long ls0, ls1, ld0, ld1; bfraw *d0, *d1; int m0, m1;
+  expconv_decode(p, layer, i0, s0, ls0, d0, ld0, m0);
+  expconv_decode(p, layer, (i1 >= 0) ? i1 : i0, s1, ls1, d1, ld1, m1);
+  xpose256x2(s0, ls0, d0, ld0, m0, s1, ls1, d1, ld1, m1, i1 >= 0, lds, tid);
 }
 
 DI void prep_mod_item(const Params& p, int item, char* lds, int tid) {
@@ -450,8 +582,10 @@
 constexpr int P0_TOTAL = P0_MOD + P0_FOUR + P0_ROPE + P0_DFTC + P0_DFT + P0_WIN + P0_WOUT + N_EXPCONV;
 
 DI void phase_prep(const Params& p, char* lds, int tid) {
-  if (blockIdx.x == 0 && tid < 64) ((unsigned*)(p.ws + O_CTR))[tid] = 0u;
-  for (int item = blockIdx.x; item < P0_TOTAL; item += gridDim.x) {
+  if (blockIdx.x == 0) { ((unsigned*)(p.ws + O_CTR))[tid] = 0u; ((unsigned*)(p.ws + O_CTR))[NTHR + tid] = 0u; }
+  if (blockIdx.x == 0) { unsigned* bw = (unsigned*)(p.ws + O_BAR); for (int i = tid; i < XCD_BAR_WORDS; i += NTHR) bw[i] = 0u; }
+  constexpr int P0_BASE = P0_TOTAL - N_EXPCONV;
+  for (int item = blockIdx.x; item < P0_BASE; item += gridDim.x) {
     int it = item;
     if (it < P0_MOD) { prep_mod_item(p, it, lds, tid); continue; }
     it -= P0_MOD;
@@ -481,13 +615,14 @@
     }
     it -= P0_DFTC;
     if (it < P0_DFT) {
-      bfraw* D = (bfraw*)(p.ws + O_DFT) + (long)it * 8192;
-      for (int ch = tid; ch < 4096; ch += NTHR) {
-        const int k = ch * 2, kk = k & 4095;
+      const int t = it & 2047;
+      bfraw* D = (bfraw*)(p.ws + O_DFT) + (long)it * 4096;
+      for (int ch = tid; ch < 2048; ch += NTHR) {
+        const int k = ch * 2;
         float sn0, cs0, sn1, cs1;
-        sincospif((float)((it * kk) & 4095) / 2048.f, &sn0, &cs0);
-        sincospif((float)((it * (kk + 1)) & 4095) / 2048.f, &sn1, &cs1);
-        *(unsigned*)(D + k) = (k < 4096) ? pack2(cs0, cs1) : pack2(-sn0, -sn1);
+        sincospif((float)((t * k) & 4095) / 2048.f, &sn0, &cs0);
+        sincospif((float)((t * (k + 1)) & 4095) / 2048.f, &sn1, &cs1);
+        *(unsigned*)(D + k) = (it < 2048) ? pack2(cs0, cs1) : pack2(sn0, sn1);
       }
       continue;
     }
@@ -515,20 +650,25 @@
       xpose_tile(src, 1024, dst, 1024, 0, lds, tid);
       continue;
     }
-    it -= P0_WOUT;
-    expconv_item(p, 0, it, lds, tid);
+  }
+  for (int i0 = blockIdx.x; i0 < N_EXPCONV; i0 += 2 * gridDim.x) {
+    const int i1 = i0 + gridDim.x;
+    expconv_pair(p, 0, i0, (i1 < N_EXPCONV) ? i1 : -1, lds, tid);
   }
 }
 
 DI void ln_stats(const float v[16], float& mean, float& rstd) {
-  float s = 0.f;
-#pragma unroll
-  for (int i = 0; i < 16; ++i) s += v[i];
-  mean = wsum(s) * (1.f / 1024.f);
-  float q = 0.f;
-#pragma unroll
-  for (int i = 0; i < 16; ++i) { const float d = v[i] - mean; q += d * d; }
-  rstd = rsqrtf(wsum(q) * (1.f / 1024.f) + 1e-5f);
+  float s = 0.f, q = 0.f;
+#pragma unroll
+  for (int i = 0; i < 16; ++i) { s += v[i]; q += v[i] * v[i]; }
+#pragma unroll
+  for (int o = 32; o; o >>= 1) {
+    const float ts = __shfl_xor(s, o), tq = __shfl_xor(q, o);
+    s += ts; q += tq;
+  }
+  mean = s * (1.f / 1024.f);
+  const float var = fmaxf(q * (1.f / 1024.f) - mean * mean, 0.f);
+  rstd = rsqrtf(var + 1e-5f);
 }
 DI void load_row16(const float* src, int lane, float v[16]) {
 #pragma unroll
@@ -572,16 +712,23 @@
 DI void phase_lnmod0(const Params& p, int tid) {
   const int w = tid >> 6, lane = tid & 63;
   const float* MOD = (const float*)(p.ws + O_MOD);
-  for (int row = blockIdx.x * NWAVE + w; row < NT + NCT; row += gridDim.x * NWAVE) {
+  const int stride = gridDim.x * NWAVE;
+  int row = blockIdx.x * NWAVE + w;
+  float nv[16];
+  if (row < NT + NCT) load_row16((row < NT) ? p.x + (long)row * 1024 : p.ctx + (long)(row - NT) * 1024, lane, nv);
+#pragma unroll 1
+  for (; row < NT + NCT; row += stride) {
     float v[16];
+#pragma unroll
+    for (int i = 0; i < 16; ++i) v[i] = nv[i];
+    const int nrow = row + stride;
+    if (nrow < NT + NCT) load_row16((nrow < NT) ? p.x + (long)nrow * 1024 : p.ctx + (long)(nrow - NT) * 1024, lane, nv);
     if (row < NT) {
-      load_row16(p.x + (long)row * 1024, lane, v);
       const float* mr = MOD + (0 * 9 + row / SEQ) * 6144;
       modulate16(v, mr, mr + 1024, lane);
       store_row16_bf((bfraw*)(p.ws + O_H) + (long)row * 1024, lane, v);
     } else {
       const int rc = row - NT;
-      load_row16(p.ctx + (long)rc * 1024, lane, v);
       const float* mr = MOD + (0 * 9 + 8) * 6144;
       modulate16(v, mr, mr + 1024, lane);
       store_row16_bf((bfraw*)(p.ws + O_HC) + (long)rc * 1024, lane, v);
@@ -593,15 +740,13 @@
   const int T = is_ctx ? CTX : SEQ;
   const bfraw* Hs = (const bfraw*)(p.ws + (is_ctx ? O_HC : O_H));
   const bfraw* W = (const bfraw*)(p.ws + O_WINT) + (long)layer * NPROJ * 1024;
-  const int r0 = tid >> 2, c8 = (tid & 3) * 8;
-  const bfraw* a0 = Hs + (long)(rt * 256 + r0) * 1024 + c8;
-  const bfraw* a1 = a0 + 128 * 1024;
-  const bfraw* b0 = W + (long)(ct * 256 + r0) * 1024 + c8;
-  const bfraw* b1 = b0 + 128 * 1024;
+  const bfraw *ap[4], *bp[4];
+  rows4(Hs, 1024, rt * 256, tid, ap);
+  rows4(W, 1024, ct * 256, tid, bp);
   char* ws = p.ws;
   if (ct <= 2 || ct == 5) {
     const float* rope = (const float*)(ws + O_ROPE);
-    gemm_tile<true>(a0, a1, b0, b1, 1024, lds, tid, [&](f32x4 (&acc)[8][4], int wr, int wc, int fr, int fq) {
+    gemm_tile<true>(ap, bp, 1024, lds, tid, [&](f32x4 (&acc)[8][4], int wr, int wc, int fr, int fq) {
       const int rowbase = rt * 256 + wr * 128;
       const int b = rowbase / T;
       const int tbase = rowbase - b * T;
@@ -667,7 +812,7 @@
       }
     });
   } else {
-    gemm_tile<false>(a0, a1, b0, b1, 1024, lds, tid, [&](f32x4 (&acc)[8][4], int wr, int wc, int fr, int fq) {
+    gemm_tile<false>(ap, bp, 1024, lds, tid, [&](f32x4 (&acc)[8][4], int wr, int wc, int fr, int fq) {
       const int rowbase = rt * 256 + wr * 128;
       const int b = rowbase / T;
       const int tbase = rowbase - b * T;
@@ -697,18 +842,13 @@
 }
 
 DI void phase_proj(const Params& p, int layer, unsigned* ctr, int* s_item, char* lds, int tid) {
-  const int n_lat = 128 * 7;
   const int nct_ctx = (layer == 0) ? 7 : 2;
-  const int n_ctx = 8 * nct_ctx;
-  for (;;) {
-    const int item = next_item(ctr, s_item, tid);
-    if (item >= n_lat + n_ctx) break;
-    if (item < n_lat) proj_item(p, layer, false, item / 7, item % 7, lds, tid);
-    else {
-      const int r = item - n_lat;
-      const int rt = r / nct_ctx, ct = (layer == 0) ? (r % nct_ctx) : (5 + r % nct_ctx);
-      proj_item(p, layer, true, rt, ct, lds, tid);
-    }
+  const int n_per = 112 + nct_ctx;
+  XQ q{0, 0, 0, -1};
+  while (next_item_s(n_per, tid, q)) {
+    const int x = q.list, i = q.idx;
+    if (i < 112) proj_item(p, layer, false, 16 * x + i / 7, i % 7, lds, tid);
+    else proj_item(p, layer, true, x, (layer == 0) ? (i - 112) : (5 + i - 112), lds, tid);
   }
 }
 
@@ -717,15 +857,13 @@
   const int K = 2 * T;
   const bfraw* A = (const bfraw*)(p.ws + (is_ctx ? O_DFTC : O_DFT));
   const bfraw* Bt = (const bfraw*)(p.ws + (is_ctx ? O_VTFC : O_VTF)) + (long)b * 256 * K;
-  const int r0 = tid >> 2, c8 = (tid & 3) * 8;
-  const bfraw* a0 = A + (long)(rt * 256 + r0) * K + c8;
-  const bfraw* a1 = a0 + 128l * K;
-  const bfraw* b0 = Bt + (long)r0 * K + c8;
-  const bfraw* b1 = b0 + 128l * K;
+  const bfraw *ap[4], *bp[4];
+  rows4(A, K, rt * 256, tid, ap);
+  rows4(Bt, K, 0, tid, bp);
   bfraw* MIX = (bfraw*)(p.ws + (is_ctx ? O_MIXC : O_MIX)) + (long)b * T * 1024;
   const float scale = is_ctx ? (1.f / 128.f) : (1.f / 512.f);
   const float* bias = p.b_four + layer * 256;
-  gemm_tile<true>(a0, a1, b0, b1, K, lds, tid, [&](f32x4 (&acc)[8][4], int wr, int wc, int fr, int fq) {
+  gemm_tile<true>(ap, bp, K, lds, tid, [&](f32x4 (&acc)[8][4], int wr, int wc, int fr, int fq) {
 #pragma unroll
     for (int n = 0; n < 4; ++n) {
       const int ncol = wc * 64 + n * 16 + fq * 4;
@@ -742,25 +880,92 @@
   });
 }
 
+DI void four_lat_item(const Params& p, int layer, int b, int rt, char* lds, int tid) {
+  const bfraw* Cm = (const bfraw*)(p.ws + O_DFT);
+  const bfraw* Sm = Cm + 2048l * 4096;
+  const bfraw* Bt = (const bfraw*)(p.ws + O_VTF) + (long)b * 256 * 8192;
+  float4* scr = (float4*)(p.ws + O_PSCR) + (long)(b * 8 + rt) * 16384;
+  bfraw* MIX = (bfraw*)(p.ws + O_MIX) + (long)b * SEQ * 1024;
+  const float scale = 1.f / 512.f;
+  const float* bias = p.b_four + layer * 256;
+  {
+    const bfraw *ap[4], *bp[4];
+    rows4(Cm, 4096, rt * 256, tid, ap);
+    rows4(Bt, 8192, 0, tid, bp);
+    gemm_tile<true>(ap, bp, 4096, lds, tid, [&](f32x4 (&acc)[8][4], int wr, int wc, int fr, int fq) {
+      const int t_ = (wr * 4 + wc) * 64 + fq * 16 + fr;
+#pragma unroll
+      for (int m = 0; m < 8; ++m)
+#pragma unroll
+        for (int n = 0; n < 4; ++n)
+          scr[(m * 4 + n) * NTHR + t_] = make_float4(acc[m][n][0], acc[m][n][1], acc[m][n][2], acc[m][n][3]);
+    });
+  }
+  {
+    const bfraw *ap[4], *bp[4];
+    rows4(Sm, 4096, rt * 256, tid, ap);
+    rows4(Bt + 4096, 8192, 0, tid, bp);
+    gemm_tile<true>(ap, bp, 4096, lds, tid, [&](f32x4 (&acc)[8][4], int wr, int wc, int fr, int fq) {
+      const int t_ = (wr * 4 + wc) * 64 + fq * 16 + fr;
+#pragma unroll
+      for (int n = 0; n < 4; ++n) {
+        const int ncol = wc * 64 + n * 16 + fq * 4;
+        const float4 bv = *(const float4*)(bias + ncol);
+#pragma unroll
+        for (int m = 0; m < 8; ++m) {
+          const int t = rt * 256 + wr * 128 + m * 16 + fr;
+          const float4 P = scr[(m * 4 + n) * NTHR + t_];
+          uint2 st;
+          st.x = pack2((P.x - acc[m][n][0]) * scale + bv.x, (P.y - acc[m][n][1]) * scale + bv.y);
+          st.y = pack2((P.z - acc[m][n][2]) * scale + bv.z, (P.w - acc[m][n][3]) * scale + bv.w);
+          *(uint2*)(MIX + (long)t * 1024 + 512 + ncol) = st;
+          if (t > 0) {
+            st.x = pack2((P.x + acc[m][n][0]) * scale + bv.x, (P.y + acc[m][n][1]) * scale + bv.y);
+            st.y = pack2((P.z + acc[m][n][2]) * scale + bv.z, (P.w + acc[m][n][3]) * scale + bv.w);
+            *(uint2*)(MIX + (long)(SEQ - t) * 1024 + 512 + ncol) = st;
+          }
+        }
+      }
+    });
+  }
+}
+
+DI void four_mid_item(const Params& p, int layer, int b, int tid) {
+  const int n = tid >> 1, half = tid & 1;
+  const bfraw* v = (const bfraw*)(p.ws + O_VTF) + ((long)b * 256 + n) * 8192 + half * 2048;
+  float s = 0.f;
+#pragma unroll 4
+  for (int k = 0; k < 2048; k += 8) {
+    const uint4 u = *(const uint4*)(v + k);
+    s += (bflo(u.x) - bfhi(u.x)) + (bflo(u.y) - bfhi(u.y)) + (bflo(u.z) - bfhi(u.z)) + (bflo(u.w) - bfhi(u.w));
+  }
+  s += __shfl_xor(s, 1);
+  if (half == 0) {
+    bfraw* MIX = (bfraw*)(p.ws + O_MIX) + ((long)b * SEQ + SEQ / 2) * 1024;
+    MIX[512 + n] = f2bf(s * (1.f / 512.f) + p.b_four[layer * 256 + n]);
+  }
+}
+
 DI void phase_mix(const Params& p, int layer, unsigned* ctr, int* s_item, char* lds, int tid) {
   char* ws = p.ws;
-  const int nF = 128, nA = 1024, nC = 512;
-  const int nFc = (layer == 0) ? 8 : 0, nAc = (layer == 0) ? 64 : 0, nCc = (layer == 0) ? 32 : 0;
-  const int total = nF + nA + nC + nFc + nAc + nCc;
-  for (;;) {
-    const int item = next_item(ctr, s_item, tid);
-    if (item >= total) break;
-    int it = item;
-    if (it < nF) { four_item(p, layer, false, it >> 4, it & 15, lds, tid); continue; }
+  const int nF = 9, nA = 128, nC = 64;
+  const int nFc = (layer == 0) ? 1 : 0, nAc = (layer == 0) ? 8 : 0, nCc = (layer == 0) ? 4 : 0;
+  const int n_per = nF + nA + nC + nFc + nAc + nCc;
+  XQ q{0, 0, 0, -1};
+  while (next_item_x(ctr, n_per, s_item, tid, q)) {
+    const int b = q.list;
+    int it = q.idx;
+    if (it < 8) { four_lat_item(p, layer, b, it, lds, tid); continue; }
+    if (it == 8) { four_mid_item(p, layer, b, tid); continue; }
     it -= nF;
-    if (it >= nA + nC && it < nA + nC + nFc) { four_item(p, layer, true, it - nA - nC, 0, lds, tid); continue; }
-    int kind, b, h, qb;
-    if (it < nA) { kind = 0; b = it >> 7; h = (it >> 4) & 7; qb = it & 15; }
-    else if (it < nA + nC) { it -= nA; kind = 1; b = it >> 6; h = (it >> 4) & 3; qb = it & 15; }
+    if (it >= nA + nC && it < nA + nC + nFc) { four_item(p, layer, true, b, 0, lds, tid); continue; }
+    int kind, h, qb;
+    if (it < nA) { kind = 0; h = it >> 4; qb = it & 15; }
+    else if (it < nA + nC) { it -= nA; kind = 1; h = it >> 4; qb = it & 15; }
     else {
       it -= nA + nC + nFc;
-      if (it < nAc) { kind = 2; b = it >> 3; h = it & 7; qb = 0; }
-      else { it -= nAc; kind = 3; b = it >> 2; h = it & 3; qb = 0; }
+      if (it < nAc) { kind = 2; h = it; qb = 0; }
+      else { it -= nAc; kind = 3; h = it; qb = 0; }
     }
     const bool isA = (kind == 0 || kind == 2), isctx = (kind >= 2);
     const int nh = isA ? 8 : 4;
@@ -787,22 +992,21 @@
   const int n_lat = 128 * 4, n_ctx = (layer == 0) ? 8 * 4 : 0;
   const bfraw* W = (const bfraw*)(p.ws + O_WOUTT) + (long)layer * 1024 * 1024;
   const float* MOD = (const float*)(p.ws + O_MOD);
-  for (;;) {
-    const int item = next_item(ctr, s_item, tid);
-    if (item >= n_lat + n_ctx) break;
-    const bool is_ctx = item >= n_lat;
-    const int r = is_ctx ? item - n_lat : item;
-    const int rt = r >> 2, ct = r & 3;
+  (void)n_lat; (void)n_ctx;
+  const int n_per = 64 + ((layer == 0) ? 4 : 0);
+  XQ q{0, 0, 0, -1};
+  while (next_item_s(n_per, tid, q)) {
+    const bool is_ctx = q.idx >= 64;
+    const int rt = is_ctx ? q.list : (16 * q.list + (q.idx >> 2));
+    const int ct = is_ctx ? (q.idx - 64) : (q.idx & 3);
     const int T = is_ctx ? CTX : SEQ;
     const bfraw* A = (const bfraw*)(p.ws + (is_ctx ? O_MIXC : O_MIX));
     const float* xin = is_ctx ? p.ctx : (layer == 0 ? p.x : p.out);
     float* X1 = (float*)(p.ws + (is_ctx ? O_X1C : O_X1));
-    const int r0 = tid >> 2, c8 = (tid & 3) * 8;
-    const bfraw* a0 = A + (long)(rt * 256 + r0) * 1024 + c8;
-    const bfraw* a1 = a0 + 128 * 1024;
-    const bfraw* b0 = W + (long)(ct * 256 + r0) * 1024 + c8;
-    const bfraw* b1 = b0 + 128 * 1024;
-    gemm_tile<true>(a0, a1, b0, b1, 1024, lds, tid, [&](f32x4 (&acc)[8][4], int wr, int wc, int fr, int fq) {
+    const bfraw *ap[4], *bp[4];
+    rows4(A, 1024, rt * 256, tid, ap);
+    rows4(W, 1024, ct * 256, tid, bp);
+    gemm_tile<true>(ap, bp, 1024, lds, tid, [&](f32x4 (&acc)[8][4], int wr, int wc, int fr, int fq) {
       const int rowbase = rt * 256 + wr * 128;
       const int b = is_ctx ? 8 : rowbase / T;
       const float* g1 = MOD + (layer * 9 + b) * 6144 + 2048;
@@ -837,7 +1041,15 @@
   __syncthreads();
   const float* MOD = (const float*)(p.ws + O_MOD);
   const int nrows = NT + ((layer == 0) ? NCT : 0);
-  for (int row = blockIdx.x * NWAVE + w; row < nrows; row += gridDim.x * NWAVE) {
+  const int stride = gridDim.x * NWAVE;
+  int row = blockIdx.x * NWAVE + w;
+  float nv[16];
+  if (row < nrows) {
+    const bool c = row >= NT;
+    load_row16((const float*)(p.ws + (c ? O_X1C : O_X1)) + (long)(c ? row - NT : row) * 1024, lane, nv);
+  }
+#pragma unroll 1
+  for (; row < nrows; row += stride) {
     const bool is_ctx = row >= NT;
     const int rr = is_ctx ? row - NT : row;
     float* X1 = (float*)(p.ws + (is_ctx ? O_X1C : O_X1)) + (long)rr * 1024;
@@ -846,13 +1058,19 @@
     const int b = rr / T, t = rr - b * T;
     const float* mr = MOD + (layer * 9 + (is_ctx ? 8 : b)) * 6144;
     float v[16];
-    load_row16(X1, lane, v);
+#pragma unroll
+    for (int i = 0; i < 16; ++i) v[i] = nv[i];
+    if (row + stride < nrows) {
+      const int nrow = row + stride;
+      const bool c = nrow >= NT;
+      load_row16((const float*)(p.ws + (c ? O_X1C : O_X1)) + (long)(c ? nrow - NT : nrow) * 1024, lane, nv);
+    }
     postnorm16(v, p.ln1_g + layer * 1024, p.ln1_b + layer * 1024, lane);
     store_row16(X1, lane, v);
     modulate16(v, mr + 3072, mr + 4096, lane);
     store_row16_bf(Hd, lane, v);
-    float mylg = -1e30f;
-#pragma unroll 2
+    float pr[16];
+#pragma unroll
     for (int e = 0; e < 16; ++e) {
       float s = 0.f;
 #pragma unroll
@@ -860,19 +1078,43 @@
         const float4 wv = *(const float4*)(wrl + e * 1024 + i * 256 + lane * 4);
         s += v[i * 4] * wv.x + v[i * 4 + 1] * wv.y + v[i * 4 + 2] * wv.z + v[i * 4 + 3] * wv.w;
       }
-      s = wsum(s);
-      if (lane == e) mylg = s;
-    }
-    float mx = mylg;
-    mx = fmaxf(mx, __shfl_xor(mx, 1)); mx = fmaxf(mx, __shfl_xor(mx, 2));
+      pr[e] = s;
+      asm volatile("" ::: "memory");
+    }
+    float r8[8], r4[4], r2[2];
+    {
+      const bool hi = (lane & 32) != 0;
+#pragma unroll
+      for (int i = 0; i < 8; ++i) { const float a = pr[i], c = pr[i + 8]; r8[i] = (hi ? c : a) + __shfl_xor(hi ? a : c, 32); }
+    }
+    {
+      const bool hi = (lane & 16) != 0;
+#pragma unroll
+      for (int i = 0; i < 4; ++i) { const float a = r8[i], c = r8[i + 4]; r4[i] = (hi ? c : a) + __shfl_xor(hi ? a : c, 16); }
+    }
+    {
+      const bool hi = (lane & 8) != 0;
+#pragma unroll
+      for (int i = 0; i < 2; ++i) { const float a = r4[i], c = r4[i + 2]; r2[i] = (hi ? c : a) + __shfl_xor(hi ? a : c, 8); }
+    }
+    float lg;
+    {
+      const bool hi = (lane & 4) != 0;
+      lg = (hi ? r2[1] : r2[0]) + __shfl_xor(hi ? r2[0] : r2[1], 4);
+    }
+    lg += __shfl_xor(lg, 2);
+    lg += __shfl_xor(lg, 1);
+    const int elane = ((lane >> 5) & 1) * 8 + ((lane >> 4) & 1) * 4 + ((lane >> 3) & 1) * 2 + ((lane >> 2) & 1);
+    float mx = lg;
     mx = fmaxf(mx, __shfl_xor(mx, 4)); mx = fmaxf(mx, __shfl_xor(mx, 8));
-    const float ex = __expf(mylg - mx);
+    mx = fmaxf(mx, __shfl_xor(mx, 16)); mx = fmaxf(mx, __shfl_xor(mx, 32));
+    const float ex = __expf(lg - mx);
     float den = ex;
-    den += __shfl_xor(den, 1); den += __shfl_xor(den, 2); den += __shfl_xor(den, 4); den += __shfl_xor(den, 8);
+    den += __shfl_xor(den, 4); den += __shfl_xor(den, 8); den += __shfl_xor(den, 16); den += __shfl_xor(den, 32);
     const float mine = ex / den;
-    if (lane < 16) {
+    if ((lane & 3) == 0) {
       float* AFF = (float*)(p.ws + (is_ctx ? O_AFFC : O_AFF));
-      AFF[((long)b * 16 + lane) * T + t] = mine;
+      AFF[((long)b * 16 + elane) * T + t] = mine;
     }
   }
 }
@@ -960,50 +1202,84 @@
 }
 
 DI void phase_topk(const Params& p, int layer, char* lds, int tid) {
-  const int n_lat = 128, n_ctx = (layer == 0) ? 128 : 0, n_conv = (layer == 1) ? N_EXPCONV : 0;
-  for (int item = blockIdx.x; item < n_lat + n_ctx + n_conv; item += gridDim.x) {
+  const int n_lat = 128, n_ctx = (layer == 0) ? 128 : 0;
+  for (int item = blockIdx.x; item < n_lat + n_ctx; item += gridDim.x) {
     int it = item;
     if (it < n_lat) { topk_item(p, false, it >> 4, it & 15, lds, tid); continue; }
     it -= n_lat;
-    if (it < n_ctx) { topk_item(p, true, it >> 4, it & 15, lds, tid); continue; }
-    it -= n_ctx;
-    expconv_item(p, 1, it, lds, tid);
-  }
-}
-
+    topk_item(p, true, it >> 4, it & 15, lds, tid);
+  }
+  if (layer == 1) {
+    const int g = gridDim.x;
+    for (int i0 = ((int)blockIdx.x + g - 128 % g) % g; i0 < N_EXPCONV; i0 += 2 * g) {
+      const int i1 = i0 + g;
+      expconv_pair(p, 1, i0, (i1 < N_EXPCONV) ? i1 : -1, lds, tid);
+    }
+  }
+}
+
+template <int VAR = 0>
 DI void phase_moe1(const Params& p, int layer, unsigned* ctr, int* s_item, char* lds, int tid) {
   const bfraw* WGU = (const bfraw*)(p.ws + O_WGU);
-  const int n_lat = 16 * 16 * 16, n_ctx = (layer == 0) ? 16 * 16 : 0;
-  for (;;) {
-    const int item = next_item(ctr, s_item, tid);
-    if (item >= n_lat + n_ctx) break;
-    const bool is_ctx = item >= n_lat;
-    const int r = is_ctx ? item - n_lat : item;
-    const int RT = is_ctx ? 1 : 16;
+  const int n_per = 512 + ((layer == 0) ? 32 : 0);
+  XQ q{0, 0, 0, -1};
+  auto decode = [&](int x, int i, int& e, int& ct, int& rt, bool& is_ctx) {
+    is_ctx = i >= 512;
+    if (!is_ctx) { e = i >> 5; const int loc = i & 31; rt = 4 * (x & 3) + (loc & 3); ct = 8 * (x >> 2) + (loc >> 2); }
+    else { const int g = x * 32 + (i - 512); e = g >> 4; ct = g & 15; rt = 0; }
+  };
+  auto load_tok = [&](int x, int i, int (&tok)[4]) {
+    int e, ct, rt; bool c;
+    decode(x, i, e, ct, rt, c);
+    const int cap = c ? CAPC : CAP;
+    const int* IDX = (const int*)(p.ws + (c ? O_IDXC : O_IDX));
+    const int r0 = (tid & 255) >> 2;
+#pragma unroll
+    for (int k = 0; k < 4; ++k) tok[k] = IDX[e * 8 * cap + rt * 256 + k * 64 + r0];
+  };
+  int tokn[4] = {0, 0, 0, 0};
+  bool have = next_item_s(n_per, tid, q);
+  if (have) load_tok(q.list, q.idx, tokn);
+  while (have) {
+    const int x = q.list, ci = q.idx;
+    int e, ct, rt; bool is_ctx;
+    decode(x, ci, e, ct, rt, is_ctx);
     const int cap = is_ctx ? CAPC : CAP, T = is_ctx ? CTX : SEQ;
-    const int e = r / (16 * RT), rem = r % (16 * RT), ct = rem / RT, rt = rem % RT;
-    const int* IDX = (const int*)(p.ws + (is_ctx ? O_IDXC : O_IDX));
     const bfraw* Hs = (const bfraw*)(p.ws + (is_ctx ? O_HC : O_H));
     bfraw* ACT = (bfraw*)(p.ws + (is_ctx ? O_ACTC : O_ACT));
-    const int r0 = tid >> 2, c8 = (tid & 3) * 8;
-    const int l0 = rt * 256 + r0, l1 = l0 + 128;
-    const int tok0 = IDX[e * 8 * cap + l0], tok1 = IDX[e * 8 * cap + l1];
-    const bfraw* a0 = Hs + ((long)(l0 / cap) * T + tok0) * 1024 + c8;
-    const bfraw* a1 = Hs + ((long)(l1 / cap) * T + tok1) * 1024 + c8;
-    const bfraw* b0 = WGU + ((long)e * 4096 + ct * 256 + r0) * 1024 + c8;
-    const bfraw* b1 = b0 + 128 * 1024;
+    const bfraw *ap[4], *bp[4];
+    {
+      const int r0 = (tid & 255) >> 2, c8 = ((tid & 3) ^ swz4(tid >> 4)) * 8;
+#pragma unroll
+      for (int i = 0; i < 4; ++i) {
+        const int l = rt * 256 + i * 64 + r0;
+        ap[i] = Hs + ((long)(l / cap) * T + tokn[i]) * 1024 + c8;
+      }
+    }
+    have = next_item_s(n_per, tid, q);
+    if (have) load_tok(q.list, q.idx, tokn);
+    rows4(WGU, 1024, e * 4096 + ct * 256, tid, bp);
     const long prow0 = (long)e * 8 * cap + rt * 256;
-    gemm_tile<true>(a0, a1, b0, b1, 1024, lds, tid, [&](f32x4 (&acc)[8][4], int wr, int wc, int fr, int fq) {
+    gemm_tile<true>(ap, bp, 1024, lds, tid, [&](f32x4 (&acc)[8][4], int wr, int wc, int fr, int fq) {
 #pragma unroll
       for (int m = 0; m < 8; ++m)
 #pragma unroll
         for (int q = 0; q < 2; ++q) {
           const int f = ct * 128 + wc * 32 + q * 16 + fq * 4;
+          if (VAR != 0) {
+            if (is_ctx || ct >= 8) continue;
+            bfraw* Yd = (bfraw*)(p.ws + O_Y);
+            uint2 st;
+            st.x = pack2(acc[m][2 * q][0] + acc[m][2 * q + 1][0], acc[m][2 * q][1] + acc[m][2 * q + 1][1]);
+            st.y = pack2(acc[m][2 * q][2] + acc[m][2 * q + 1][2], acc[m][2 * q][3] + acc[m][2 * q + 1][3]);
+            *(uint2*)(Yd + (prow0 + wr * 128 + m * 16 + fr) * 1024 + f) = st;
+            continue;
+          }
           float sv[4];
 #pragma unroll
           for (int j = 0; j < 4; ++j) {
             const float g = acc[m][2 * q][j], u = acc[m][2 * q + 1][j];
-            sv[j] = g / (1.f + __expf(-g)) * u;
+            sv[j] = g * u * __builtin_amdgcn_rcpf(1.f + __builtin_amdgcn_exp2f(-LOG2E * g));
           }
           uint2 st;
           st.x = pack2(sv[0], sv[1]);
@@ -1016,24 +1292,22 @@
 
 DI void phase_moe2(const Params& p, int layer, unsigned* ctr, int* s_item, char* lds, int tid) {
   const bfraw* WD = (const bfraw*)(p.ws + O_WD);
-  const int n_lat = 16 * 4 * 16, n_ctx = (layer == 0) ? 16 * 4 : 0;
-  for (;;) {
-    const int item = next_item(ctr, s_item, tid);
-    if (item >= n_lat + n_ctx) break;
-    const bool is_ctx = item >= n_lat;
-    const int r = is_ctx ? item - n_lat : item;
-    const int RT = is_ctx ? 1 : 16;
+  const int n_per = 128 + ((layer == 0) ? 8 : 0);
+  XQ q{0, 0, 0, -1};
+  while (next_item_s(n_per, tid, q)) {
+    const int x = q.list;
+    const bool is_ctx = q.idx >= 128;
     const int cap = is_ctx ? CAPC : CAP;
-    const int e = r / (4 * RT), rem = r % (4 * RT), ct = rem / RT, rt = rem % RT;
+    int e, ct, rt;
+    if (!is_ctx) { e = (x >> 2) + 2 * (q.idx >> 4); const int loc = q.idx & 15; rt = 4 * (x & 3) + (loc & 3); ct = loc >> 2; }
+    else { const int g = x * 8 + (q.idx - 128); e = g >> 2; ct = g & 3; rt = 0; }
     const bfraw* ACT = (const bfraw*)(p.ws + (is_ctx ? O_ACTC : O_ACT));
     bfraw* Y = (bfraw*)(p.ws + (is_ctx ? O_YC : O_Y));
-    const int r0 = tid >> 2, c8 = (tid & 3) * 8;
     const long prow0 = (long)e * 8 * cap + rt * 256;
-    const bfraw* a0 = ACT + (prow0 + r0) * FF + c8;
-    const bfraw* a1 = a0 + 128 * FF;
-    const bfraw* b0 = WD + ((long)e * 1024 + ct * 256 + r0) * FF + c8;
-    const bfraw* b1 = b0 + 128 * FF;
-    gemm_tile<true>(a0, a1, b0, b1, FF, lds, tid, [&](f32x4 (&acc)[8][4], int wr, int wc, int fr, int fq) {
+    const bfraw *ap[4], *bp[4];
+    rows4(ACT + prow0 * FF, FF, 0, tid, ap);
+    rows4(WD, FF, e * 1024 + ct * 256, tid, bp);
+    gemm_tile<true>(ap, bp, FF, lds, tid, [&](f32x4 (&acc)[8][4], int wr, int wc, int fr, int fq) {
 #pragma unroll
       for (int m = 0; m < 8; ++m)
 #pragma unroll
@@ -1052,23 +1326,51 @@
   const int w = tid >> 6, lane = tid & 63;
   const float* MOD = (const float*)(p.ws + O_MOD);
   const int nrows = NT + ((layer == 0) ? NCT : 0);
-  for (int row = blockIdx.x * NWAVE + w; row < nrows; row += gridDim.x * NWAVE) {
+  const int stride = gridDim.x * NWAVE;
+  int row = blockIdx.x * NWAVE + w;
+  if (row >= nrows) return;
+  uint4 nsl0, nsl1;
+  float nv[16];
+  {
+    const bool c = row >= NT;
+    const int r = c ? row - NT : row;
+    const short* SL = (const short*)(p.ws + (c ? O_SLOTC : O_SLOT)) + (long)r * 16;
+    nsl0 = *(const uint4*)SL; nsl1 = *(const uint4*)(SL + 8);
+    load_row16((const float*)(p.ws + (c ? O_X1C : O_X1)) + (long)r * 1024, lane, nv);
+  }
+#pragma unroll 1
+  for (; row < nrows; row += stride) {
     const bool is_ctx = row >= NT;
     const int rr = is_ctx ? row - NT : row;
     const int T = is_ctx ? CTX : SEQ, cap = is_ctx ? CAPC : CAP;
     const int b = rr / T;
-    const float* X1 = (const float*)(p.ws + (is_ctx ? O_X1C : O_X1)) + (long)rr * 1024;
-    const short* SLOT = (const short*)(p.ws + (is_ctx ? O_SLOTC : O_SLOT)) + (long)rr * 16;
     const float* GATE = (const float*)(p.ws + (is_ctx ? O_GATEC : O_GATE));
     const bfraw* Y = (const bfraw*)(p.ws + (is_ctx ? O_YC : O_Y));
     const float* mr = MOD + (layer * 9 + (is_ctx ? 8 : b)) * 6144;
+    const uint4 sl0 = nsl0, sl1 = nsl1;
+    float v[16];
+#pragma unroll
+    for (int i = 0; i < 16; ++i) v[i] = nv[i];
+    {
+      const int nrow = row + stride;
+      if (nrow < nrows) {
+        const bool c = nrow >= NT;
+        const int r = c ? nrow - NT : nrow;
+        const short* SL = (const short*)(p.ws + (c ? O_SLOTC : O_SLOT)) + (long)r * 16;
+        nsl0 = *(const uint4*)SL; nsl1 = *(const uint4*)(SL + 8);
+        load_row16((const float*)(p.ws + (c ? O_X1C : O_X1)) + (long)r * 1024, lane, nv);
+      }
+    }
+    const unsigned slw[8] = {sl0.x, sl0.y, sl0.z, sl0.w, sl1.x, sl1.y, sl1.z, sl1.w};
     float y[16];
 #pragma unroll
     for (int i = 0; i < 16; ++i) y[i] = 0.f;
+#pragma unroll
     for (int e = 0; e < 16; ++e) {
-      const int s = SLOT[e];
-      if (s >= 0) {
-        const long prow = (long)(e * 8 + b) * cap + s;
+      const unsigned wd = slw[e >> 1];
+      const int sv = (int)(short)((e & 1) ? (wd >> 16) : (wd & 0xffffu));
+      if (sv >= 0) {
+        const long prow = (long)(e * 8 + b) * cap + sv;
         const float g = GATE[prow];
         const bfraw* yr = Y + prow * 1024;
 #pragma unroll
@@ -1079,8 +1381,7 @@
         }
       }
     }
-    float v[16], g2[16];
-    load_row16(X1, lane, v);
+    float g2[16];
     load_row16(mr + 5120, lane, g2);
 #pragma unroll
     for (int i = 0; i < 16; ++i) v[i] = ALPHA * v[i] + g2[i] * y[i];
@@ -1118,21 +1419,43 @@
 __global__ void __launch_bounds__(NTHR) fwd_kernel(Params p) {
   extern __shared__ __attribute__((aligned(16))) char smem[];
   __shared__ int s_item;
+  __shared__ uint4 xb_words;
   const int wave_id = __builtin_amdgcn_readfirstlane((int)(threadIdx.x >> 6));
+  if (threadIdx.x == 0) xb_words = make_uint4(0u, 0u, 0u, 0u);
+  __syncthreads();
+  unsigned* barw = (unsigned*)(p.ws + O_BAR);
   for (int ph = p.ph_lo; ph < p.ph_hi; ++ph) {
-    if (ph > p.ph_lo) cg::this_grid().sync();
+    if (ph > p.ph_lo) {
+      if (ph == 1) {
+        cg::this_grid().sync();
+        int t0;
+        asm volatile("v_mbcnt_lo_u32_b32 %0, -1, 0\n\tv_mbcnt_hi_u32_b32 %0, -1, %0" : "=v"(t0));
+        xcd_barrier_post(barw, t0 + wave_id * 64);
+      } else {
+        int t0;
+        asm volatile("v_mbcnt_lo_u32_b32 %0, -1, 0\n\tv_mbcnt_hi_u32_b32 %0, -1, %0" : "=v"(t0));
+        xcd_barrier(barw, (volatile unsigned*)&xb_words, t0 + wave_id * 64);
+      }
+    }
     int tid;
     asm volatile("v_mbcnt_lo_u32_b32 %0, -1, 0\n\tv_mbcnt_hi_u32_b32 %0, -1, %0" : "=v"(tid));
     tid += wave_id * 64;
-    unsigned* ctr = (unsigned*)(p.ws + O_CTR) + ph;
+    unsigned* ctr = (unsigned*)(p.ws + O_CTR) + ph * 8;
     run_phase(p, ph, ctr, &s_item, smem, tid);
+#ifdef PROBE_VAR
+    if (ph >= 2 && ((ph - 2) & 7) == 5) {
+      cg::this_grid().sync();
+      asm volatile("" : "+v"(tid));
+      phase_moe1<PROBE_VAR>(p, (ph - 2) >> 3, ctr + 32 * 8, &s_item, smem, tid);
+    }
+#endif
 #if DUP_MASK
     {
       const int bit = (ph == 0) ? 8 : (ph == 1) ? 9 : ((ph - 2) & 7);
       if ((DUP_MASK >> bit) & 1) {
         cg::this_grid().sync();
         asm volatile("" : "+v"(tid));
-        run_phase(p, ph, ctr + 32, &s_item, smem, tid);
+        run_phase(p, ph, ctr + 32 * 8, &s_item, smem, tid);
       }
     }
 #endif
```

Result: faster. 4.785 ms (-15.5%).
